# Kernel tuning notes

Measured on AMD Instinct MI355X. Metric: run time of the kernel, lower is better.

The kernel has to match this reference:

```python
"""One inference step (DEPTH layers) of a Hymba-style hybrid decoder trunk serving a prompt group and a sample group with the same weights.

Layer: n = RMSNorm(x); one combined input projection n @ w_in whose 2560 columns are partitioned into
  attention head group: q, k, v (8 heads x 64)  and  RG-LRU channel group: x_rnn (512), gate (512).
  Mixer B: causal dilated sliding-window attention, every head runs 3 (window, dilation) branches
    (128,1), (512,4), (2048,16) over keys gathered by stride (distances 0, d, 2d, ..., window),
    T5 relative-position bias (32 log buckets, shared table); branches merged by softmax denominators.
  Mixer A: width-4 causal depthwise conv -> RG-LRU (block-diagonal gates, c = 8), times GeLU(gate).
  Per-group RMSNorm, concat [attn | rnn] -> w_out, residual add; RMSNorm -> squared-ReLU MLP -> residual add.
Final RMSNorm.

Inputs: x_prompt (BATCH, SEQ, D_MODEL); x_sample (DEC_BATCH, DEC_SEQ, D_MODEL);
  cache_k, cache_v (DEPTH, DEC_BATCH, min(2048, PAST_LEN), 8, 64): K/V of the last min(2048, PAST_LEN) past positions, oldest first;
  state_conv (DEPTH, DEC_BATCH, 3, 512): last 3 conv input rows; state_h (DEPTH, DEC_BATCH, 512): RG-LRU state.
Output tuple:
  y_prompt (BATCH, SEQ, D_MODEL), y_sample (DEC_BATCH, DEC_SEQ, D_MODEL),
  new_k_prompt, new_v_prompt (DEPTH, BATCH, min(2048, SEQ), 8, 64)  last window rows of the prompt,
  new_conv_prompt (DEPTH, BATCH, 3, 512), new_h_prompt (DEPTH, BATCH, 512),
  new_k_sample, new_v_sample (DEPTH, DEC_BATCH, DEC_SEQ, 8, 64)  rows appended to the window buffer,
  new_conv_sample (DEPTH, DEC_BATCH, 3, 512), new_h_sample (DEPTH, DEC_BATCH, 512).
"""
import math
import jax, jax.numpy as jnp
from jax import lax

D_MODEL = 1024
BATCH = 16
SEQ = 2048
DEPTH = 1
DEC_BATCH = 128
DEC_SEQ = 8
PAST_LEN = 8192

MIX_WIDTH = D_MODEL
ATT_WIDTH = MIX_WIDTH // 2
LRU_WIDTH = MIX_WIDTH - ATT_WIDTH
HEAD_DIM = 64
N_ATT_HEADS = ATT_WIDTH // HEAD_DIM
N_LRU_BLOCKS = 8
LRU_BLOCK = LRU_WIDTH // N_LRU_BLOCKS
CONV_WIDTH = 4
LRU_C = 8.0
D_FF = 4 * D_MODEL
DILATED_CONFIGS = ((128, 1), (512, 4), (2048, 16))
WIN_MAX = max(w for w, _ in DILATED_CONFIGS)
N_BUCKETS = 32
BUCKET_MAX_DIST = WIN_MAX
NORM_EPS = 1e-6
NEG_INF = -1e30
IN_COLS = 3 * ATT_WIDTH + 2 * LRU_WIDTH


def rms_norm(x, g):
    x32 = x.astype(jnp.float32)
    y = x32 * lax.rsqrt(jnp.mean(x32 * x32, axis=-1, keepdims=True) + NORM_EPS)
    return (y * g.astype(jnp.float32)).astype(x.dtype)


def t5_bucket(dist):
    max_exact = N_BUCKETS // 2
    d_f = jnp.maximum(dist, max_exact).astype(jnp.float32)
    large = max_exact + (jnp.log(d_f / max_exact) / math.log(BUCKET_MAX_DIST / max_exact)
                         * (N_BUCKETS - max_exact)).astype(jnp.int32)
    large = jnp.minimum(large, N_BUCKETS - 1)
    return jnp.where(dist < max_exact, dist, large)


def branch_bias(rel_bias, dilation, span):
    dist = jnp.arange(span + 1, dtype=jnp.int32) * dilation
    return rel_bias[t5_bucket(dist)].astype(jnp.float32).T


def dilated_branch_prompt(q, k, v, bias, dilation, span):
    b, s, h, dh = q.shape
    L = s // dilation
    blk = span
    nb = -(-L // blk)
    lp = nb * blk

    def to_sub(t):
        t = t.reshape(b, L, dilation, h, dh).transpose(0, 2, 3, 1, 4)
        t = jnp.pad(t, ((0, 0), (0, 0), (0, 0), (0, lp - L), (0, 0)))
        return t.reshape(b, dilation, h, nb, blk, dh)

    def with_prev(t):
        prev = jnp.pad(t, ((0, 0), (0, 0), (0, 0), (1, 0), (0, 0), (0, 0)))[:, :, :, :-1]
        return jnp.concatenate([prev, t], axis=4)

    qb = to_sub(q)
    kk = with_prev(to_sub(k))
    vv = with_prev(to_sub(v))
    qi = jnp.arange(blk)[:, None]
    ki = jnp.arange(2 * blk)[None, :]
    rel = blk + qi - ki
    in_band = (rel >= 0) & (rel <= span)
    first_blk = (jnp.arange(nb)[:, None, None] == 0) & (ki[None] < blk)
    mask = in_band[None] & ~first_blk
    bias_m = bias[:, jnp.clip(rel, 0, span)]
    logits = jnp.einsum('bchnqd,bchnkd->bchnqk', qb, kk).astype(jnp.float32) * (dh ** -0.5)
    logits = logits + bias_m[None, None, :, None]
    logits = jnp.where(mask[None, None, None], logits, NEG_INF)
    m = jnp.max(logits, axis=-1, keepdims=True)
    p = jnp.exp(logits - m)
    den = jnp.sum(p, axis=-1, keepdims=True)
    o = jnp.einsum('bchnqk,bchnkd->bchnqd', p, vv.astype(jnp.float32)) / den
    lse = (m + jnp.log(den))[..., 0]
    o = o.reshape(b, dilation, h, lp, dh)[:, :, :, :L].transpose(0, 3, 1, 2, 4).reshape(b, s, h, dh)
    lse = lse.reshape(b, dilation, h, lp)[:, :, :, :L].transpose(0, 3, 1, 2).reshape(b, s, h)
    return o, lse


def dilated_branch_sample(q, k_all, v_all, bias, dilation, span, n_buf):
    t, dh = q.shape[1], q.shape[3]
    idx = n_buf + jnp.arange(t)[:, None] - dilation * jnp.arange(span + 1)[None, :]
    valid = idx >= 0
    idx = jnp.maximum(idx, 0)
    kg = k_all[:, idx]
    vg = v_all[:, idx]
    logits = jnp.einsum('bthd,btjhd->bthj', q, kg).astype(jnp.float32) * (dh ** -0.5)
    logits = logits + bias[None, None]
    logits = jnp.where(valid[None, :, None, :], logits, NEG_INF)
    m = jnp.max(logits, axis=-1, keepdims=True)
    p = jnp.exp(logits - m)
    den = jnp.sum(p, axis=-1, keepdims=True)
    o = jnp.einsum('bthj,btjhd->bthd', p, vg.astype(jnp.float32)) / den[..., 0][..., None]
    lse = (m + jnp.log(den))[..., 0]
    return o, lse


def combine_branches(outs, lses):
    w = jax.nn.softmax(jnp.stack(lses, axis=0), axis=0)
    return jnp.einsum('gbth,gbthd->bthd', w, jnp.stack(outs, axis=0))


def causal_conv(x, buf, w, b):
    t = x.shape[1]
    xp = jnp.concatenate([buf.astype(x.dtype), x], axis=1)
    y = b
    for j in range(CONV_WIDTH):
        y = y + w[j] * xp[:, j:j + t]
    return y, xp[:, xp.shape[1] - (CONV_WIDTH - 1):]


def rg_lru(xc, h0, wa, ba, wx, bx, lam):
    b, t, c = xc.shape
    x32 = xc.astype(jnp.float32)
    xb = x32.reshape(b, t, N_LRU_BLOCKS, LRU_BLOCK)
    r = jax.nn.sigmoid(jnp.einsum('btgi,gio->btgo', xb, wa) + ba).reshape(b, t, c)
    gi = jax.nn.sigmoid(jnp.einsum('btgi,gio->btgo', xb, wx) + bx).reshape(b, t, c)
    log_a = -LRU_C * r * jax.nn.softplus(-lam.astype(jnp.float32))
    a = jnp.exp(log_a)
    u = jnp.sqrt(-jnp.expm1(2.0 * log_a)) * (gi * x32)

    def step(h, au):
        a_t, u_t = au
        h = a_t * h + u_t
        return h, h

    h_last, hs = lax.scan(step, h0.astype(jnp.float32), (a.transpose(1, 0, 2), u.transpose(1, 0, 2)))
    return hs.transpose(1, 0, 2), h_last


def hybrid_layer(x, conv_buf, h0, k_buf, v_buf, norm1_g, w_in, rel_bias, conv_w, conv_b,
                 gate_a_w, gate_a_b, gate_x_w, gate_x_b, lru_lambda, att_out_g, rnn_out_g,
                 w_out, norm2_g, w_mlp_in, w_mlp_out):
    b, t, _ = x.shape
    n = rms_norm(x, norm1_g)
    proj = n @ w_in
    q, k, v, xr, gr = jnp.split(
        proj, [ATT_WIDTH, 2 * ATT_WIDTH, 3 * ATT_WIDTH, 3 * ATT_WIDTH + LRU_WIDTH], axis=-1)
    q = q.reshape(b, t, N_ATT_HEADS, HEAD_DIM)
    k = k.reshape(b, t, N_ATT_HEADS, HEAD_DIM)
    v = v.reshape(b, t, N_ATT_HEADS, HEAD_DIM)

    outs, lses = [], []
    if k_buf is None:
        for (win, dil) in DILATED_CONFIGS:
            span = win // dil
            o, l = dilated_branch_prompt(q, k, v, branch_bias(rel_bias, dil, span), dil, span)
            outs.append(o)
            lses.append(l)
        keep = min(WIN_MAX, t)
        new_k, new_v = k[:, t - keep:], v[:, t - keep:]
        conv_buf = jnp.zeros((b, CONV_WIDTH - 1, LRU_WIDTH), x.dtype)
        h0 = jnp.zeros((b, LRU_WIDTH), jnp.float32)
        state_dtype = x.dtype
    else:
        n_buf = k_buf.shape[1]
        k_all = jnp.concatenate([k_buf.astype(k.dtype), k], axis=1)
        v_all = jnp.concatenate([v_buf.astype(v.dtype), v], axis=1)
        for (win, dil) in DILATED_CONFIGS:
            span = win // dil
            o, l = dilated_branch_sample(q, k_all, v_all, branch_bias(rel_bias, dil, span), dil, span, n_buf)
            outs.append(o)
            lses.append(l)
        new_k, new_v = k, v
        state_dtype = h0.dtype
    att = combine_branches(outs, lses).astype(x.dtype).reshape(b, t, ATT_WIDTH)

    xc, new_conv = causal_conv(xr, conv_buf, conv_w, conv_b)
    hs, h_last = rg_lru(xc, h0, gate_a_w, gate_a_b, gate_x_w, gate_x_b, lru_lambda)
    rnn = (hs * jax.nn.gelu(gr.astype(jnp.float32))).astype(x.dtype)

    mixed = jnp.concatenate([rms_norm(att, att_out_g), rms_norm(rnn, rnn_out_g)], axis=-1)
    x = x + mixed @ w_out
    hmid = rms_norm(x, norm2_g) @ w_mlp_in
    x = x + jnp.square(jax.nn.relu(hmid)) @ w_mlp_out
    return x, new_k, new_v, new_conv, h_last.astype(state_dtype)


def setup_inputs(seed: int = 0) -> dict:
    key = jax.random.key(seed)
    ks = jax.random.split(key, 24)
    n_buf = min(WIN_MAX, PAST_LEN)

    def nrm(k, shape, scale):
        return jax.random.normal(k, shape, jnp.float32) * scale

    a0 = jax.random.uniform(ks[14], (DEPTH, LRU_WIDTH), jnp.float32, 0.9, 0.999)
    s0 = a0 ** (1.0 / LRU_C)
    lru_lambda = jnp.log(s0) - jnp.log1p(-s0)
    return {
        "x_prompt": nrm(ks[0], (BATCH, SEQ, D_MODEL), 1.0),
        "x_sample": nrm(ks[1], (DEC_BATCH, DEC_SEQ, D_MODEL), 1.0),
        "cache_k": nrm(ks[2], (DEPTH, DEC_BATCH, n_buf, N_ATT_HEADS, HEAD_DIM), 1.0),
        "cache_v": nrm(ks[3], (DEPTH, DEC_BATCH, n_buf, N_ATT_HEADS, HEAD_DIM), 1.0),
        "state_conv": nrm(ks[4], (DEPTH, DEC_BATCH, CONV_WIDTH - 1, LRU_WIDTH), 1.0),
        "state_h": nrm(ks[5], (DEPTH, DEC_BATCH, LRU_WIDTH), 0.5),
        "norm1_g": 1.0 + nrm(ks[6], (DEPTH, D_MODEL), 0.02),
        "w_in": nrm(ks[7], (DEPTH, D_MODEL, IN_COLS), D_MODEL ** -0.5),
        "rel_bias": nrm(ks[8], (N_BUCKETS, N_ATT_HEADS), 0.5),
        "conv_w": nrm(ks[9], (DEPTH, CONV_WIDTH, LRU_WIDTH), CONV_WIDTH ** -0.5),
        "conv_b": nrm(ks[10], (DEPTH, LRU_WIDTH), 0.02),
        "gate_a_w": nrm(ks[11], (DEPTH, N_LRU_BLOCKS, LRU_BLOCK, LRU_BLOCK), LRU_BLOCK ** -0.5),
        "gate_a_b": nrm(ks[12], (DEPTH, N_LRU_BLOCKS, LRU_BLOCK), 0.02),
        "gate_x_w": nrm(ks[13], (DEPTH, N_LRU_BLOCKS, LRU_BLOCK, LRU_BLOCK), LRU_BLOCK ** -0.5),
        "gate_x_b": nrm(ks[15], (DEPTH, N_LRU_BLOCKS, LRU_BLOCK), 0.02),
        "lru_lambda": lru_lambda,
        "att_out_g": 1.0 + nrm(ks[16], (DEPTH, ATT_WIDTH), 0.02),
        "rnn_out_g": 1.0 + nrm(ks[17], (DEPTH, LRU_WIDTH), 0.02),
        "w_out": nrm(ks[18], (DEPTH, MIX_WIDTH, D_MODEL), MIX_WIDTH ** -0.5),
        "norm2_g": 1.0 + nrm(ks[19], (DEPTH, D_MODEL), 0.02),
        "w_mlp_in": nrm(ks[20], (DEPTH, D_MODEL, D_FF), D_MODEL ** -0.5),
        "w_mlp_out": nrm(ks[21], (DEPTH, D_FF, D_MODEL), D_FF ** -0.5),
        "final_g": 1.0 + nrm(ks[22], (D_MODEL,), 0.02),
    }


def reference(x_prompt, x_sample, cache_k, cache_v, state_conv, state_h, norm1_g, w_in, rel_bias,
              conv_w, conv_b, gate_a_w, gate_a_b, gate_x_w, gate_x_b, lru_lambda, att_out_g,
              rnn_out_g, w_out, norm2_g, w_mlp_in, w_mlp_out, final_g):
    xp, xs = x_prompt, x_sample
    kp_l, vp_l, cp_l, hp_l = [], [], [], []
    ks_l, vs_l, cs_l, hs_l = [], [], [], []
    for l in range(DEPTH):
        w = (norm1_g[l], w_in[l], rel_bias, conv_w[l], conv_b[l], gate_a_w[l], gate_a_b[l],
             gate_x_w[l], gate_x_b[l], lru_lambda[l], att_out_g[l], rnn_out_g[l], w_out[l],
             norm2_g[l], w_mlp_in[l], w_mlp_out[l])
        xp, kp, vp, cp, hp = hybrid_layer(xp, None, None, None, None, *w)
        xs, kn, vn, cn, hn = hybrid_layer(xs, state_conv[l], state_h[l], cache_k[l], cache_v[l], *w)
        kp_l.append(kp)
        vp_l.append(vp)
        cp_l.append(cp)
        hp_l.append(hp)
        ks_l.append(kn)
        vs_l.append(vn)
        cs_l.append(cn)
        hs_l.append(hn)
    y_prompt = rms_norm(xp, final_g)
    y_sample = rms_norm(xs, final_g)
    return (y_prompt, y_sample,
            jnp.stack(kp_l), jnp.stack(vp_l), jnp.stack(cp_l), jnp.stack(hp_l),
            jnp.stack(ks_l), jnp.stack(vs_l), jnp.stack(cs_l), jnp.stack(hs_l))
```

## Files before the change

kernel.hip:

```cpp
#include <hip/hip_runtime.h>
#include <cstdio>
#include <cstdint>

constexpr int DM = 1024, NB = 16, SEQ = 2048, DECB = 128, DECT = 8, NH = 8, HD = 64, ATT = 512, LRU = 512, FF = 4096, NIN = 2560;
constexpr int MP = NB * SEQ;
constexpr int MS = DECB * DECT;
constexpr int MT = MP + MS;
constexpr int NCACHE = 2048;
constexpr float NORM_EPS = 1e-6f;
constexpr float NEGV = -1e30f;
constexpr float LOG2E = 1.4426950408889634f;
constexpr float QSCALE = 0.125f * LOG2E;
constexpr size_t OFF_Y = 0;
constexpr size_t OFF_NKP = (size_t)MT * DM;
constexpr size_t OFF_NVP = OFF_NKP + (size_t)MP * ATT;
constexpr size_t OFF_NCP = OFF_NVP + (size_t)MP * ATT;
constexpr size_t OFF_NHP = OFF_NCP + (size_t)NB * 3 * LRU;
constexpr size_t OFF_NKS = OFF_NHP + (size_t)NB * LRU;
constexpr size_t OFF_NVS = OFF_NKS + (size_t)MS * ATT;
constexpr size_t OFF_NCS = OFF_NVS + (size_t)MS * ATT;
constexpr size_t OFF_NHS = OFF_NCS + (size_t)DECB * 3 * LRU;
constexpr size_t OUT_TOTAL = OFF_NHS + (size_t)DECB * LRU;
static_assert(OUT_TOTAL == 69500928, "output size");

namespace pg8 {
#define PG8_LAS __attribute__((address_space(3)))
typedef unsigned short bf16_t;
typedef short bf16x8 __attribute__((ext_vector_type(8)));
typedef float f32x4 __attribute__((ext_vector_type(4)));
typedef unsigned u32x4 __attribute__((ext_vector_type(4)));
constexpr int BM = 256, BK = 64, HALF = 128, HTB = HALF * BK * 2  , STAGE_BYTES = 8 * HTB, NXCD = 8, WGM = 8;

__host__ __device__ __forceinline__ int lds_byte(int r, int c) { const int st = (r >> 4) * 2 + (c >> 5), rr = r & 15, cc = c & 31, ob = rr * 64 + cc * 2; return st * 1024 + (ob ^ (((ob >> 9) & 1) << 5)); }
__host__ __device__ __forceinline__ void stage_rc(int b, int& R, int& C) { const int st = b / 1024, sb = b % 1024, swz = sb ^ (((sb >> 9) & 1) << 5); R = (st >> 1) * 16 + swz / 64; C = (st & 1) * 32 + (swz % 64) / 2; }
__host__ __device__ __forceinline__ int perm32(int rho) { const int n = rho >> 4, i = rho & 15; return 8 * (i >> 2) + 4 * n + (i & 3); }

struct Unit { int pm, pn; int ko = 0; };
struct Gemm { const bf16_t* A; const bf16_t* Bt; int M, N, K; int ld = 0; };

struct StaticOrder {
    int nM, nN, nwg, G, c;
    __host__ __device__ void init(int M, int N, int G_, int c_) { nM = M / BM; nN = N / BM; nwg = nM * nN; G = G_; c = c_; }
    __host__ __device__ bool next(int i, Unit& u) const {
        const long L = (long)i * G + c; if (L >= nwg) return false;
        int wgid = (int)L; { const int q = nwg / NXCD, r = nwg % NXCD, xcd = wgid % NXCD, off = wgid / NXCD; wgid = (xcd < r ? xcd * (q + 1) : r * (q + 1) + (xcd - r) * q) + off; }
        const int nig = WGM * nN, gid = wgid / nig, fm = gid * WGM, gsz = (nM - fm) < WGM ? (nM - fm) : WGM;
        u.pm = fm + ((wgid % nig) % gsz); u.pn = (wgid % nig) / gsz; return true;
    }
    __device__ __forceinline__ void a_ready(const Unit&) const {}
    __device__ __forceinline__ void done(const Unit&) const {}
};

__device__ __forceinline__ unsigned cvt_pk_bf16(float lo, float hi) { unsigned r; asm volatile("v_cvt_pk_bf16_f32 %0, %1, %2" : "=v"(r) : "v"(lo), "v"(hi)); return r; }
__device__ __forceinline__ u32x4 pack8(const f32x4 v0, const f32x4 v1) { u32x4 w; w.x = cvt_pk_bf16(v0[0], v0[1]); w.y = cvt_pk_bf16(v0[2], v0[3]); w.z = cvt_pk_bf16(v1[0], v1[1]); w.w = cvt_pk_bf16(v1[2], v1[3]); return w; }

struct EpiInProj {
    static constexpr bool PERM = true, AFTER_DRAIN = false;
    bf16_t* proj; float* out; float qscale;
    __device__ __forceinline__ void operator()(const f32x4 (&acc)[2][2][4][2], const Unit& u, int wr, int wc, int fr, int fq) const {
        const int row0 = u.pm * BM + wr * 64 + fr, col0 = u.pn * BM + wc * 32 + 8 * fq;
        const int kind = u.pn >> 1;
        const float sc = (kind == 0) ? qscale : 1.f;
        float* fdst = nullptr;
        if (kind == 1 || kind == 2) {
            const bool smp = u.pm >= (MP / BM);
            const size_t off = smp ? (kind == 1 ? OFF_NKS : OFF_NVS) : (kind == 1 ? OFF_NKP : OFF_NVP);
            const int frow = smp ? row0 - MP : row0;
            fdst = out + off + (size_t)frow * ATT + (col0 - kind * ATT);
        }
#pragma unroll
        for (int ai = 0; ai < 2; ++ai)
#pragma unroll
            for (int m = 0; m < 4; ++m) { bf16_t* rowp = proj + (size_t)(row0 + ai * HALF + m * 16) * NIN + col0;
#pragma unroll
                for (int bj = 0; bj < 2; ++bj) { const f32x4 v0 = acc[ai][bj][m][0] * sc, v1 = acc[ai][bj][m][1] * sc;
                    *(u32x4*)(rowp + bj * HALF) = pack8(v0, v1);
                    if (fdst) { float* fp = fdst + (size_t)(ai * HALF + m * 16) * ATT + bj * HALF; __builtin_nontemporal_store(v0, (f32x4*)fp); __builtin_nontemporal_store(v1, (f32x4*)(fp + 4)); } } }
    }
};
struct EpiWout {
    static constexpr bool PERM = true, AFTER_DRAIN = false;
    const float* xp; const float* xs; bf16_t* x1b; float* ss1;
    __device__ __forceinline__ void operator()(const f32x4 (&acc)[2][2][4][2], const Unit& u, int wr, int wc, int fr, int fq) const {
        const int row0 = u.pm * BM + wr * 64 + fr, col0 = u.pn * BM + wc * 32 + 8 * fq;
        const float* xin = (u.pm >= (MP / BM)) ? xs + (size_t)(row0 - MP) * DM : xp + (size_t)row0 * DM;
#pragma unroll
        for (int ai = 0; ai < 2; ++ai)
#pragma unroll
            for (int m = 0; m < 4; ++m) { const int dr = ai * HALF + m * 16; const float* xr = xin + (size_t)dr * DM + col0; bf16_t* br = x1b + (size_t)(row0 + dr) * DM + col0;
                float ss = 0.f;
#pragma unroll
                for (int bj = 0; bj < 2; ++bj) { const f32x4 a0 = *(const f32x4*)(xr + bj * HALF), a1 = *(const f32x4*)(xr + bj * HALF + 4);
                    const f32x4 v0 = acc[ai][bj][m][0] + a0, v1 = acc[ai][bj][m][1] + a1;
                    *(u32x4*)(br + bj * HALF) = pack8(v0, v1);
                    ss += (v0[0] * v0[0] + v0[1] * v0[1]) + (v0[2] * v0[2] + v0[3] * v0[3]) + (v1[0] * v1[0] + v1[1] * v1[1]) + (v1[2] * v1[2] + v1[3] * v1[3]); }
                ss += __shfl_xor(ss, 16); ss += __shfl_xor(ss, 32);
                if (fq == 0) ss1[(size_t)(row0 + dr) * 16 + u.pn * 4 + wc] = ss; }
    }
};
struct EpiUp {
    static constexpr bool PERM = true, AFTER_DRAIN = false;
    bf16_t* hb; const float* ss1;
    __device__ __forceinline__ void operator()(const f32x4 (&acc)[2][2][4][2], const Unit& u, int wr, int wc, int fr, int fq) const {
        const int row0 = u.pm * BM + wr * 64 + fr, col0 = u.pn * BM + wc * 32 + 8 * fq;
        float rs2[2];
#pragma unroll
        for (int t = 0; t < 2; ++t) { const int r = row0 + (fq >> 1) * HALF + (2 * (fq & 1) + t) * 16; const f32x4* sp = (const f32x4*)(ss1 + (size_t)r * 16);
            const f32x4 s0 = sp[0], s1 = sp[1], s2 = sp[2], s3 = sp[3]; const f32x4 s = (s0 + s1) + (s2 + s3);
            rs2[t] = 1.0f / sqrtf(((s[0] + s[1]) + (s[2] + s[3])) * (1.0f / DM) + NORM_EPS); }
        float rstd[8];
#pragma unroll
        for (int e = 0; e < 8; ++e) rstd[e] = __shfl((e & 1) ? rs2[1] : rs2[0], (e >> 1) * 16 + fr);
#pragma unroll
        for (int ai = 0; ai < 2; ++ai)
#pragma unroll
            for (int m = 0; m < 4; ++m) { bf16_t* rowp = hb + (size_t)(row0 + ai * HALF + m * 16) * FF + col0; const float rs = rstd[ai * 4 + m];
#pragma unroll
                for (int bj = 0; bj < 2; ++bj) { f32x4 v0 = acc[ai][bj][m][0] * rs, v1 = acc[ai][bj][m][1] * rs;
#pragma unroll
                    for (int i = 0; i < 4; ++i) { const float a = fmaxf(v0[i], 0.f), b = fmaxf(v1[i], 0.f); v0[i] = a * a; v1[i] = b * b; }
                    *(u32x4*)(rowp + bj * HALF) = pack8(v0, v1); } }
    }
};
struct EpiDown {
    static constexpr bool PERM = true, AFTER_DRAIN = false;
    bf16_t* xb;
    __device__ __forceinline__ void operator()(const f32x4 (&acc)[2][2][4][2], const Unit& u, int wr, int wc, int fr, int fq) const {
        const int row0 = u.pm * BM + wr * 64 + fr, col0 = u.pn * BM + wc * 32 + 8 * fq;
#pragma unroll
        for (int ai = 0; ai < 2; ++ai)
#pragma unroll
            for (int m = 0; m < 4; ++m) { bf16_t* yr = xb + (size_t)(row0 + ai * HALF + m * 16) * DM + col0;
#pragma unroll
                for (int bj = 0; bj < 2; ++bj) { const u32x4 w = *(const u32x4*)(yr + bj * HALF);
                    const f32x4 a0 = {__uint_as_float(w.x << 16), __uint_as_float(w.x & 0xffff0000u), __uint_as_float(w.y << 16), __uint_as_float(w.y & 0xffff0000u)};
                    const f32x4 a1 = {__uint_as_float(w.z << 16), __uint_as_float(w.z & 0xffff0000u), __uint_as_float(w.w << 16), __uint_as_float(w.w & 0xffff0000u)};
                    *(u32x4*)(yr + bj * HALF) = pack8(acc[ai][bj][m][0] + a0, acc[ai][bj][m][1] + a1); } }
    }
};

struct EpiSlab {
    static constexpr bool PERM = false, AFTER_DRAIN = false;
    float* slab;
    __device__ __forceinline__ void operator()(const f32x4 (&acc)[2][2][4][2], const Unit& u, int wr, int wc, int fr, int fq) const {
        const int row0 = (u.pm - MP / BM) * BM + wr * 64 + fr, col0 = u.pn * BM + wc * 32 + 4 * fq;
        float* base = slab + (size_t)(u.ko >> 8) * MS * DM;
#pragma unroll
        for (int ai = 0; ai < 2; ++ai)
#pragma unroll
            for (int m = 0; m < 4; ++m) { float* yr = base + (size_t)(row0 + ai * HALF + m * 16) * DM + col0;
#pragma unroll
                for (int bj = 0; bj < 2; ++bj) { *(f32x4*)(yr + bj * HALF) = acc[ai][bj][m][0]; *(f32x4*)(yr + bj * HALF + 16) = acc[ai][bj][m][1]; } }
    }
};
struct SplitKOrder {
    int G, c, KS;
    __device__ __forceinline__ bool next(int i, Unit& u) const { const int L = i * G + c; if (L >= 16 * KS) return false; u.pn = L & 3; u.ko = ((L >> 2) % KS) * 256; u.pm = MP / BM + L / (4 * KS); return true; }
    __device__ __forceinline__ void a_ready(const Unit&) const {}
    __device__ __forceinline__ void done(const Unit&) const {}
};

template <class Epi, class Sched, bool ALIGN_EPI = false, bool SP2 = false>
__device__ __forceinline__ void gemm_phase(PG8_LAS unsigned char* lds, const Gemm g, const Sched& S, const Epi& E) {
    int tid_ = threadIdx.x; asm volatile("" : "+v"(tid_));
    const int tid = tid_, wid = __builtin_amdgcn_readfirstlane(tid >> 6), lane = tid & 63, wr = wid >> 2, wc = wid & 3, fr = lane & 15, fq = lane >> 4;
    const int nt = g.K / BK, K = g.ld ? g.ld : g.K;
    unsigned voffA[2], voffB[2];
#pragma unroll
    for (int i = 0; i < 2; ++i) { int R, C; stage_rc(tid * 16 + i * 8192, R, C); const int Rb = Epi::PERM ? ((R & ~31) + perm32(R & 31)) : R;
        voffA[i] = (unsigned)(R * K + C) * 2u; voffB[i] = (unsigned)(Rb * K + C) * 2u; }
    const size_t kstep = (size_t)(BK * 2);
    const size_t hstep = (size_t)HALF * K * 2;
    const size_t tstep = 2 * hstep;
    const unsigned ldsw = (unsigned)wid * 1024u;
    const int aoff = lds_byte(wr * 64 + fr, fq * 8), boff = lds_byte(wc * 32 + fr, fq * 8);
#define PG8_SA(b, h) (((b) * 2 + (h)) * HTB)
#define PG8_SB(b, h) ((4 + (b) * 2 + (h)) * HTB)
#define PG8_STAGE(bufoff, gbase, voff) do { _Pragma("unroll") for (int _i = 0; _i < 2; ++_i) \
        __builtin_amdgcn_global_load_lds((const unsigned*)((const char*)(gbase) + (voff)[_i]), (PG8_LAS unsigned*)(lds + (bufoff) + ldsw + _i * 8192), 16, 0, 0); } while (0)
#define PG8_LDA(dst, b, h) do { _Pragma("unroll") for (int m = 0; m < 4; ++m) _Pragma("unroll") for (int k = 0; k < 2; ++k) dst[m][k] = *(const PG8_LAS bf16x8*)(lds + PG8_SA(b, h) + aoff + m * 2048 + k * 1024); } while (0)
#define PG8_LDB(dst, b, h) do { _Pragma("unroll") for (int n = 0; n < 2; ++n) _Pragma("unroll") for (int k = 0; k < 2; ++k) dst[n][k] = *(const PG8_LAS bf16x8*)(lds + PG8_SB(b, h) + boff + n * 2048 + k * 1024); } while (0)
#define PG8_MMA(ai, bj, At, Bt) do { __builtin_amdgcn_s_setprio(1); _Pragma("unroll") for (int m = 0; m < 4; ++m) _Pragma("unroll") for (int n = 0; n < 2; ++n) _Pragma("unroll") for (int k = 0; k < 2; ++k) \
        acc[ai][bj][m][n] = __builtin_amdgcn_mfma_f32_16x16x32_bf16(Bt[n][k], At[m][k], acc[ai][bj][m][n], 0, 0, 0); __builtin_amdgcn_s_setprio(0); } while (0)
#define PG8_WAIT_V(n) asm volatile("s_waitcnt vmcnt(" #n ")" ::: "memory")
#define PG8_WAIT_L(n) asm volatile("s_waitcnt lgkmcnt(" #n ")" ::: "memory")
#define PG8_BAR __builtin_amdgcn_s_barrier()
#define PG8_SCHED __builtin_amdgcn_sched_barrier(0)
    Unit cur, nxt; int ui = 0;
    if (!S.next(0, cur)) return;
    f32x4 acc[2][2][4][2];
#pragma unroll
    for (int a = 0; a < 2; ++a)
#pragma unroll
        for (int b = 0; b < 2; ++b)
#pragma unroll
            for (int m = 0; m < 4; ++m)
#pragma unroll
                for (int n = 0; n < 2; ++n) acc[a][b][m][n] = (f32x4){0.f, 0.f, 0.f, 0.f};
    bf16x8 At[4][2], B0[2][2], B1[2][2];
    const char* cA = (const char*)g.A + (size_t)cur.pm * tstep + (size_t)cur.ko * 2; const char* cB = (const char*)g.Bt + (size_t)cur.pn * tstep + (size_t)cur.ko * 2;
    S.a_ready(cur);
    if constexpr (SP2) {
        PG8_STAGE(PG8_SB(0, 0), cB, voffB); PG8_STAGE(PG8_SB(0, 1), cB + hstep, voffB); PG8_STAGE(PG8_SA(0, 0), cA, voffA); PG8_STAGE(PG8_SA(0, 1), cA + hstep, voffA);
        if (wr == 1) PG8_BAR;
        PG8_WAIT_V(2); PG8_BAR;
        PG8_STAGE(PG8_SB(1, 0), cB + kstep, voffB); PG8_STAGE(PG8_SA(1, 0), cA + kstep, voffA); PG8_STAGE(PG8_SB(1, 1), cB + hstep + kstep, voffB);
        PG8_WAIT_V(6); PG8_BAR;
    } else {
        PG8_STAGE(PG8_SB(0, 0), cB, voffB); PG8_STAGE(PG8_SA(0, 0), cA, voffA); PG8_STAGE(PG8_SB(0, 1), cB + hstep, voffB); PG8_STAGE(PG8_SA(0, 1), cA + hstep, voffA);
        if (wr == 1) PG8_BAR;
        PG8_WAIT_V(4); PG8_BAR;
        PG8_STAGE(PG8_SB(1, 0), cB + kstep, voffB); PG8_STAGE(PG8_SA(1, 0), cA + kstep, voffA); PG8_STAGE(PG8_SB(1, 1), cB + hstep + kstep, voffB);
        PG8_WAIT_V(6); PG8_BAR;
    }
    for (;;) {
        const bool has_next = S.next(ui + 1, nxt);
        const char* nA = has_next ? (const char*)g.A + (size_t)nxt.pm * tstep + (size_t)nxt.ko * 2 : cA; const char* nB = has_next ? (const char*)g.Bt + (size_t)nxt.pn * tstep + (size_t)nxt.ko * 2 : cB;
        for (int t = 0; t < nt; t += 2) {
            const bool last = (t == nt - 2);
            const char* a1 = cA + (size_t)(t + 1) * kstep;
            const char* a2 = last ? nA : cA + (size_t)(t + 2) * kstep; const char* b2 = last ? nB : cB + (size_t)(t + 2) * kstep;
            const char* a3 = a2 + kstep; const char* b3 = b2 + kstep;
            if (last && has_next) S.a_ready(nxt);
            if constexpr (SP2) {
            PG8_LDB(B0, 0, 0); PG8_LDB(B1, 0, 1); PG8_SCHED; PG8_LDA(At, 0, 0); PG8_STAGE(PG8_SA(1, 1), a1 + hstep, voffA);
            PG8_WAIT_V(8); PG8_WAIT_L(0); PG8_BAR; PG8_MMA(0, 0, At, B0); PG8_MMA(0, 1, At, B1); PG8_BAR; PG8_SCHED;
            PG8_LDA(At, 0, 1); PG8_STAGE(PG8_SB(0, 0), b2, voffB); PG8_STAGE(PG8_SB(0, 1), b2 + hstep, voffB); PG8_STAGE(PG8_SA(0, 0), a2, voffA);
            PG8_WAIT_V(8); PG8_WAIT_L(0); PG8_BAR; PG8_MMA(1, 0, At, B0); PG8_MMA(1, 1, At, B1); PG8_BAR; PG8_SCHED;
            PG8_LDB(B0, 1, 0); PG8_LDB(B1, 1, 1); PG8_SCHED; PG8_LDA(At, 1, 0); PG8_STAGE(PG8_SA(0, 1), a2 + hstep, voffA);
            PG8_WAIT_V(8); PG8_WAIT_L(0); PG8_BAR; PG8_MMA(0, 0, At, B0); PG8_MMA(0, 1, At, B1); PG8_BAR; PG8_SCHED;
            PG8_LDA(At, 1, 1); PG8_STAGE(PG8_SB(1, 0), b3, voffB); PG8_STAGE(PG8_SB(1, 1), b3 + hstep, voffB); PG8_STAGE(PG8_SA(1, 0), a3, voffA);
            PG8_WAIT_V(8); PG8_WAIT_L(0); PG8_BAR; PG8_MMA(1, 0, At, B0); PG8_MMA(1, 1, At, B1); PG8_BAR; PG8_SCHED;
            } else {
            PG8_LDB(B0, 0, 0); PG8_SCHED; PG8_LDA(At, 0, 0); PG8_STAGE(PG8_SA(1, 1), a1 + hstep, voffA);
            PG8_WAIT_L(8); PG8_BAR; PG8_WAIT_L(0); PG8_MMA(0, 0, At, B0); PG8_BAR; PG8_SCHED;
            PG8_LDB(B1, 0, 1); PG8_STAGE(PG8_SB(0, 0), b2, voffB);
            PG8_BAR; PG8_WAIT_L(0); PG8_MMA(0, 1, At, B1); PG8_BAR;
            PG8_LDA(At, 0, 1); PG8_STAGE(PG8_SA(0, 0), a2, voffA);
            PG8_BAR; PG8_WAIT_L(0); PG8_MMA(1, 0, At, B0); PG8_BAR; PG8_SCHED;
            PG8_STAGE(PG8_SB(0, 1), b2 + hstep, voffB);
            PG8_WAIT_V(6); PG8_BAR; PG8_MMA(1, 1, At, B1); PG8_BAR;
            PG8_LDB(B0, 1, 0); PG8_SCHED; PG8_LDA(At, 1, 0); PG8_STAGE(PG8_SA(0, 1), a2 + hstep, voffA);
            PG8_WAIT_L(8); PG8_BAR; PG8_WAIT_L(0); PG8_MMA(0, 0, At, B0); PG8_BAR; PG8_SCHED;
            PG8_LDB(B1, 1, 1); PG8_STAGE(PG8_SB(1, 0), b3, voffB);
            PG8_BAR; PG8_WAIT_L(0); PG8_MMA(0, 1, At, B1); PG8_BAR;
            PG8_LDA(At, 1, 1); PG8_STAGE(PG8_SA(1, 0), a3, voffA);
            PG8_BAR; PG8_WAIT_L(0); PG8_MMA(1, 0, At, B0); PG8_BAR; PG8_SCHED;
            PG8_STAGE(PG8_SB(1, 1), b3 + hstep, voffB);
            PG8_WAIT_V(6); PG8_BAR; PG8_MMA(1, 1, At, B1); PG8_BAR;
            }
        }
        if constexpr (ALIGN_EPI) { if (wr == 0) PG8_BAR; }
        if constexpr (!Epi::AFTER_DRAIN) { E(acc, cur, wr, wc, fr, fq); S.done(cur); }
        if (!has_next) break;
#pragma unroll
        for (int a = 0; a < 2; ++a)
#pragma unroll
            for (int b = 0; b < 2; ++b)
#pragma unroll
                for (int m = 0; m < 4; ++m)
#pragma unroll
                    for (int n = 0; n < 2; ++n) acc[a][b][m][n] = (f32x4){0.f, 0.f, 0.f, 0.f};
        cur = nxt; cA = nA; cB = nB; ++ui;
        if constexpr (ALIGN_EPI) { if (wr == 1) PG8_BAR; }
    }
    PG8_WAIT_V(0);
    if constexpr (!ALIGN_EPI) { if (wr == 0) PG8_BAR; }
    PG8_BAR;
    if constexpr (Epi::AFTER_DRAIN) { E.fused(acc, cur, wr, wc, fr, fq, lds, wid, lane); S.done(cur); }
#undef PG8_SA
#undef PG8_SB
#undef PG8_STAGE
#undef PG8_LDA
#undef PG8_LDB
#undef PG8_MMA
#undef PG8_WAIT_V
#undef PG8_WAIT_L
#undef PG8_BAR
#undef PG8_SCHED
}
}

constexpr size_t MiB = 1u << 20;
constexpr size_t WS_CTL = 0, CTL_ZERO_BYTES = 64 * 1024;
constexpr size_t WS_WIN = 1 * MiB;
constexpr size_t WS_WOUT = 8 * MiB;
constexpr size_t WS_W1 = 10 * MiB;
constexpr size_t WS_W2 = 18 * MiB;
constexpr size_t WS_GW = 26 * MiB;
constexpr size_t WS_SS1 = 27 * MiB;
constexpr size_t WS_SUMA = 30 * MiB, WS_SUMH = 31 * MiB;
constexpr size_t WS_LSE = 32 * MiB;
constexpr size_t WS_LSES = 36 * MiB;
constexpr size_t WS_OBS = 37 * MiB;
constexpr size_t WS_XRS = 43 * MiB;
constexpr size_t WS_XN = 64 * MiB;
constexpr size_t WS_PROJ = 132 * MiB;
constexpr size_t WS_OB = 300 * MiB;
constexpr size_t WS_MIXED = 400 * MiB;
constexpr size_t WS_X1B = 468 * MiB;
constexpr size_t WS_HB = 536 * MiB;
constexpr size_t WS_Y2 = 804 * MiB;
constexpr size_t WS_SLAB = 840 * MiB;
constexpr size_t WS_END = 904 * MiB;
static_assert(WS_WIN + (size_t)NIN * DM * 2 <= WS_WOUT && WS_SS1 + (size_t)MT * 16 * 4 <= WS_SUMA && WS_LSE + (size_t)3 * MT * 8 * 4 <= WS_LSES && WS_OBS + (size_t)4 * MS * 512 * 2 <= WS_XN, "ws map 1");
static_assert(WS_XN + (size_t)MT * DM * 2 <= WS_PROJ && WS_PROJ + (size_t)MT * NIN * 2 <= WS_OB && WS_OB + (size_t)3 * MT * 512 * 2 <= WS_MIXED && WS_MIXED + (size_t)MT * DM * 2 <= WS_X1B && WS_X1B + (size_t)MT * DM * 2 <= WS_HB && WS_HB + (size_t)MT * FF * 2 <= WS_Y2 && WS_Y2 + (size_t)MT * LRU * 2 <= WS_SLAB && WS_SLAB + (size_t)16 * MS * DM * 4 <= WS_END, "ws map 2");
constexpr int CW_BAR = 4096;

constexpr int RING_OFF = 0, RING_BYTES = 131072;
constexpr int LDSCTL_OFF = RING_BYTES, MISC_OFF = LDSCTL_OFF + 320;
constexpr int GWL_OFF = LDSCTL_OFF + 1024;
constexpr int HAL_OFF = GWL_OFF + 16384;
constexpr int LDS_BYTES = HAL_OFF + 8192;
constexpr int BT_OFF = 0;
constexpr int TS_OFF = 18432;
constexpr int TS_STRIDE = 2112;
constexpr int CW_OFF = TS_OFF + 8 * TS_STRIDE * 4;
constexpr int CB_OFF = CW_OFF + 8192;
constexpr int STG_OFF = CB_OFF + 2048;
static_assert(STG_OFF + 8 * 4096 <= RING_BYTES, "P2 LDS scratch");

#define GAS __attribute__((address_space(1)))
#define LAS __attribute__((address_space(3)))
typedef unsigned short bf16;
typedef unsigned v4u __attribute__((ext_vector_type(4)));
typedef unsigned v2u __attribute__((ext_vector_type(2)));
typedef float f32x4 __attribute__((ext_vector_type(4)));
typedef float f32x16 __attribute__((ext_vector_type(16)));
typedef short bf16x8 __attribute__((ext_vector_type(8)));
typedef GAS unsigned gu32;
#define RLX_AGENT __ATOMIC_RELAXED, __HIP_MEMORY_SCOPE_AGENT
#define LDS_WAIT() asm volatile("s_waitcnt lgkmcnt(0)" ::: "memory")
#define VM_WAIT() asm volatile("s_waitcnt vmcnt(0)" ::: "memory")
#define MFMA32(a, b, c) __builtin_amdgcn_mfma_f32_32x32x16_bf16((a), (b), (c), 0, 0, 0)
__device__ __forceinline__ unsigned cvtpk(float lo, float hi) { typedef float f2_t __attribute__((ext_vector_type(2))); typedef __bf16 b2_t __attribute__((ext_vector_type(2))); f2_t v = {lo, hi}; b2_t b = __builtin_convertvector(v, b2_t); return __builtin_bit_cast(unsigned, b); }
__device__ __forceinline__ float bflo(unsigned w) { return __uint_as_float(w << 16); }
__device__ __forceinline__ float bfhi(unsigned w) { return __uint_as_float(w & 0xffff0000u); }
__device__ __forceinline__ bf16x8 pack8f(const f32x4 a, const f32x4 b) { v4u p; p.x = cvtpk(a[0], a[1]); p.y = cvtpk(a[2], a[3]); p.z = cvtpk(b[0], b[1]); p.w = cvtpk(b[2], b[3]); return __builtin_bit_cast(bf16x8, p); }
template <int S> __device__ __forceinline__ bf16x8 pack_step(const f32x16& x) { v4u p; p.x = cvtpk(x[8 * S], x[8 * S + 1]); p.y = cvtpk(x[8 * S + 2], x[8 * S + 3]); p.z = cvtpk(x[8 * S + 4], x[8 * S + 5]); p.w = cvtpk(x[8 * S + 6], x[8 * S + 7]); return __builtin_bit_cast(bf16x8, p); }
__device__ __forceinline__ float lo_half(float x) { auto rr = __builtin_amdgcn_permlane32_swap(__float_as_uint(x), __float_as_uint(x), false, false); return __uint_as_float(rr[0]); }
__device__ __forceinline__ float hi_half(float x) { auto rr = __builtin_amdgcn_permlane32_swap(__float_as_uint(x), __float_as_uint(x), false, false); return __uint_as_float(rr[1]); }
__device__ __forceinline__ float ex2(float x) { return __builtin_amdgcn_exp2f(x); }
__device__ __forceinline__ f32x16 zero16() { f32x16 z;
#pragma unroll
    for (int i = 0; i < 16; ++i) z[i] = 0.f; return z; }
__device__ __forceinline__ bf16x8 make_E(int s, int lane) { const int kk = (lane & 31) - 16 * s - 8 * (lane >> 5); bf16x8 e;
#pragma unroll
    for (int i = 0; i < 8; ++i) e[i] = (i == kk) ? (short)0x3F80 : (short)0; return e; }
__device__ __forceinline__ bf16x8 make_F(int s, int lane) { const int j = lane & 31, hb = lane >> 5; const bool on = ((j >> 4) == s) && (((j >> 2) & 1) == hb); const int kk = ((j >> 3) & 1) * 4 + (j & 3); bf16x8 e;
#pragma unroll
    for (int i = 0; i < 8; ++i) e[i] = (on && i == kk) ? (short)0x3F80 : (short)0; return e; }
__device__ __forceinline__ float wave_sum(float v) {
#pragma unroll
    for (int o = 1; o < 64; o <<= 1) v += __shfl_xor(v, o);
    return v;
}
__device__ __forceinline__ int t5_bucket(int dist) {
    if (dist < 16) return dist;
    const float df = (float)dist;
    int large = 16 + (int)(logf(df / 16.0f) / 4.852030263919617f * 16.0f);
    return large < 31 ? large : 31;
}

typedef short v4i16_t __attribute__((ext_vector_type(4)));
__device__ __forceinline__ bf16x8 vt_frag(const LAS unsigned char* img, int s, int nb, int lane) {
    const int hi = lane >> 5, a = (lane >> 4) & 1, q = (lane & 15) >> 2, p = lane & 3;
    const int r0 = 16 * s + 4 * hi + q, c16 = 4 * nb + 2 * a + (p >> 1), sw = (r0 >> 1) & 7;
    const LAS unsigned char* p0 = img + r0 * 128 + 16 * (c16 ^ sw) + 8 * (p & 1);
    const LAS unsigned char* p1 = img + (r0 + 8) * 128 + 16 * (c16 ^ sw ^ 4) + 8 * (p & 1);
    const v4i16_t lo = __builtin_amdgcn_ds_read_tr16_b64_v4i16((LAS v4i16_t*)p0), hh = __builtin_amdgcn_ds_read_tr16_b64_v4i16((LAS v4i16_t*)p1);
    return __builtin_shufflevector(lo, hh, 0, 1, 2, 3, 4, 5, 6, 7);
}
#define XB_TMO      128
#define XB_XCNT(j)  (256  + 64 * (j))
#define XB_XSUB(j)  (1280 + 64 * (j))
#define XB_XGEN(j)  (2304 + 64 * (j))
#define XB_TOP      3328
#define XB_TOPGEN   3392
#define XCD_BAR_WORDS 3456
#define XB_SPIN_CAP (1u << 18)

__device__ __forceinline__ unsigned xb_ld(unsigned* p)              { return __hip_atomic_load(p, __ATOMIC_RELAXED, __HIP_MEMORY_SCOPE_AGENT); }
__device__ __forceinline__ unsigned xb_add(unsigned* p, unsigned v) { return __hip_atomic_fetch_add(p, v, __ATOMIC_RELAXED, __HIP_MEMORY_SCOPE_AGENT); }
__device__ __forceinline__ unsigned xb_xcc_id() { return (unsigned)__builtin_amdgcn_s_getreg((3 << 11) | 20) & 0xFu; }
#define XB_SPIN(cond, bar) do { unsigned _sp = 0; while (cond) { __builtin_amdgcn_s_sleep(1); \
    if ((++_sp & 255u) == 0u) { if (xb_ld(&(bar)[XB_TMO])) break; if (_sp > XB_SPIN_CAP) { atomicAdd(&(bar)[XB_TMO], 1u); break; } } } } while (0)

struct XcdBarrier {
    unsigned* bar; unsigned x;
    volatile LAS unsigned* st;
};

__device__ __forceinline__ XcdBarrier xcd_barrier_post(unsigned* bar, volatile LAS unsigned* st) {
    XcdBarrier b; b.bar = bar; b.x = xb_xcc_id(); b.st = st;
    if (threadIdx.x == 0) (void)xb_add(&bar[XB_XCNT(b.x)], 1u);
    return b;
}
__device__ __forceinline__ void xcd_barrier_complete(unsigned* bar, unsigned x, unsigned& nloc, unsigned& nx) {
    const unsigned G = gridDim.x * gridDim.y * gridDim.z;
    unsigned sum, cnt, mine, sp = 0u;
    for (;;) {
        sum = 0u; cnt = 0u; mine = 0u;
#pragma unroll
        for (unsigned j = 0; j < 16; ++j) { const unsigned c = xb_ld(&bar[XB_XCNT(j)]); sum += c; cnt += (c > 0u) ? 1u : 0u; mine = (j == x) ? c : mine; }
        if (sum == G) break;
        __builtin_amdgcn_s_sleep(1);
        if ((++sp & 255u) == 0u) { if (xb_ld(&bar[XB_TMO])) break; if (sp > XB_SPIN_CAP) { atomicAdd(&bar[XB_TMO], 1u); break; } }
    }
    nloc = mine > 0u ? mine : 1u; nx = cnt > 0u ? cnt : 1u;
}

__device__ __forceinline__ void xcd_barrier(const XcdBarrier& b) {
    asm volatile("s_waitcnt vmcnt(0)" ::: "memory");
    __syncthreads();
    if (threadIdx.x == 0) {
        unsigned* bar = b.bar;
        __builtin_amdgcn_s_waitcnt(0);
        unsigned nloc = b.st[0], nx = b.st[1];
        if (nloc == 0u) { xcd_barrier_complete(bar, b.x, nloc, nx); b.st[0] = nloc; b.st[1] = nx; }
        const unsigned old = xb_add(&bar[XB_XSUB(b.x)], 1u);
        const unsigned gen = old / nloc;
        if (old + 1u == (gen + 1u) * nloc) {
            __builtin_amdgcn_fence(__ATOMIC_RELEASE, "agent");
            asm volatile("s_waitcnt vmcnt(0)" ::: "memory");
            const unsigned og = xb_add(&bar[XB_TOP], 1u);
            const unsigned tg = og / nx;
            if (og + 1u == (tg + 1u) * nx) xb_add(&bar[XB_TOPGEN], 1u);
            else XB_SPIN(xb_ld(&bar[XB_TOPGEN]) == tg, bar);
            __builtin_amdgcn_fence(__ATOMIC_ACQUIRE, "agent");
            xb_add(&bar[XB_XGEN(b.x)], 1u);
            asm volatile("s_waitcnt vmcnt(0)" ::: "memory");
        } else {
            XB_SPIN(xb_ld(&bar[XB_XGEN(b.x)]) == gen, bar);
            __builtin_amdgcn_fence(__ATOMIC_ACQUIRE, "agent");
            asm volatile("s_waitcnt vmcnt(0)" ::: "memory");
        }
    }
    __syncthreads();
}

__device__ __forceinline__ void p0_transpose_item(const float* W, const float* gain, int K, int N, bf16* WT, LAS float* scr, int item, int lane) {
    const int nblk = N / 32, kb = item / nblk, nb = item % nblk, k0 = 64 * kb, n0 = 32 * nb;
    const GAS float* wp = (const GAS float*)W + (size_t)(k0 + (lane >> 5)) * N + n0 + (lane & 31);
    float v[32];
#pragma unroll
    for (int i = 0; i < 32; ++i) v[i] = __builtin_nontemporal_load(wp + (size_t)(2 * i) * N);
    if (gain) {
#pragma unroll
        for (int i = 0; i < 32; ++i) v[i] *= ((const GAS float*)gain)[k0 + 2 * i + (lane >> 5)];
    }
#pragma unroll
    for (int i = 0; i < 32; ++i) scr[(2 * i + (lane >> 5)) * 33 + (lane & 31)] = v[i];
    LDS_WAIT(); asm volatile("" ::: "memory");
    const int c = lane & 7;
#pragma unroll
    for (int j = 0; j < 4; ++j) { const int n = (lane >> 3) + 8 * j; const LAS float* s = scr + (8 * c) * 33 + n;
        v4u o; o.x = cvtpk(s[0 * 33], s[1 * 33]); o.y = cvtpk(s[2 * 33], s[3 * 33]); o.z = cvtpk(s[4 * 33], s[5 * 33]); o.w = cvtpk(s[6 * 33], s[7 * 33]);
        *(GAS v4u*)(WT + (size_t)(n0 + n) * K + k0 + 8 * c) = o; }
    LDS_WAIT(); asm volatile("" ::: "memory");
}
template <int NR>
__device__ __forceinline__ void rms_rows_to_bf16(const float* xp, const float* xs, const float* g, bf16* xn, int m0, int stride, int lane) {
    f32x4 v[NR][4];
#pragma unroll
    for (int r = 0; r < NR; ++r) { const int m = m0 + r * stride; const int mc = m < MT ? m : MT - 1;
        const GAS f32x4* xr = (const GAS f32x4*)(mc < MP ? xp + (size_t)mc * DM : xs + (size_t)(mc - MP) * DM) + lane;
#pragma unroll
        for (int j = 0; j < 4; ++j) v[r][j] = __builtin_nontemporal_load(xr + 64 * j); }
    const GAS f32x4* gr = (const GAS f32x4*)g + lane;
    f32x4 gg[4];
#pragma unroll
    for (int j = 0; j < 4; ++j) gg[j] = gr[64 * j];
#pragma unroll
    for (int r = 0; r < NR; ++r) { const int m = m0 + r * stride;
        float s = 0.f;
#pragma unroll
        for (int j = 0; j < 4; ++j) s += (v[r][j].x * v[r][j].x + v[r][j].y * v[r][j].y) + (v[r][j].z * v[r][j].z + v[r][j].w * v[r][j].w);
        const float rstd = 1.0f / sqrtf(wave_sum(s) * (1.f / DM) + NORM_EPS);
        if (m < MT) { GAS v2u* o8 = (GAS v2u*)(xn + (size_t)m * DM) + lane;
#pragma unroll
            for (int j = 0; j < 4; ++j) { v2u w; w.x = cvtpk(v[r][j].x * rstd * gg[j].x, v[r][j].y * rstd * gg[j].y); w.y = cvtpk(v[r][j].z * rstd * gg[j].z, v[r][j].w * rstd * gg[j].w); o8[64 * j] = w; } } }
}

__device__ __forceinline__ void build_tables(LAS unsigned char* lds, const float* rel_bias, const float* conv_w, const float* conv_b, const bf16* gw, int g, int tid) {
    LAS float* bt = (LAS float*)(lds + BT_OFF);
    for (int i = tid; i < 3 * 8 * 192; i += 512) { const int g = i / 1536, h = (i / 192) & 7, idx = i % 192, j = idx - 31; const int dil = g == 0 ? 1 : (g == 1 ? 4 : 16);
        bt[i] = (j >= 0 && j <= 128) ? rel_bias[t5_bucket(j * dil) * 8 + h] * LOG2E : NEGV; }
    LAS float* ts = (LAS float*)(lds + TS_OFF);
    for (int i = tid; i < 8 * TS_STRIDE; i += 512) { const int h = i / TS_STRIDE, idx = i % TS_STRIDE, dl = idx - 8; float v = NEGV;
        if (dl >= 0 && dl <= 2055) { const int m = (dl <= 128 ? 1 : 0) + (((dl & 3) == 0 && dl <= 512) ? 1 : 0) + (((dl & 15) == 0 && dl <= 2048) ? 1 : 0);
            if (m > 0) v = (m == 1 ? 0.f : (m == 2 ? 1.f : 1.5849625007211562f)) + rel_bias[t5_bucket(dl) * 8 + h] * LOG2E; }
        ts[i] = v; }
    LAS float* cw = (LAS float*)(lds + CW_OFF);
    for (int i = tid; i < 4 * 512; i += 512) cw[i] = conv_w[i];
    LAS float* cb = (LAS float*)(lds + CB_OFF);
    for (int i = tid; i < 512; i += 512) cb[i] = conv_b[i];
    for (int i = tid; i < 1024; i += 512) { const int mat = i >> 9, orow = (i >> 3) & 63, chn = i & 7;
        const v4u v = *(const GAS v4u*)((const GAS bf16*)gw + ((size_t)(mat * 8 + g) * 64 + orow) * 64 + chn * 8);
        *(LAS v4u*)(lds + GWL_OFF + mat * 8192 + orow * 128 + 16 * (chn ^ ((orow >> 1) & 7))) = v; }
}

template <int NT>
__device__ __forceinline__ void pa_body(const GAS bf16* proj, GAS bf16* po, GAS float* plse, const LAS float* tb0, LAS unsigned char* stg, int rowq, unsigned offk0, unsigned ostep, unsigned ostepq, int lane, const bf16x8 E0, const bf16x8 E1) {
    const int hi = lane >> 5, kv = lane & 31;
    bf16x8 qf[4];
    { const GAS bf16* pq = proj + (size_t)rowq * NIN + hi * 8;
#pragma unroll
      for (int ks = 0; ks < 4; ++ks) qf[ks] = *(const GAS bf16x8*)(pq + 16 * ks); }
    v4u kr[NT][4];
#pragma unroll
    for (int j = 0; j < NT; ++j)
#pragma unroll
        for (int i = 0; i < 4; ++i) { const int row = 8 * i + (lane >> 3); const unsigned ch = (unsigned)((lane & 7) ^ ((row >> 1) & 7));
            kr[j][i] = *(const GAS v4u*)(proj + (offk0 + (unsigned)j * ostep + (unsigned)i * (ostep >> 2) + 512u + 8u * ch)); }
    LAS unsigned char* wr = stg + 16 * lane;
    const LAS unsigned char* rd0 = stg + kv * 128;
    const int sw = (kv >> 1) & 7;
    const f32x16 zero = zero16();
    f32x16 p[NT];
#pragma unroll
    for (int j = 0; j < NT; ++j) {
#pragma unroll
        for (int i = 0; i < 4; ++i) *(LAS v4u*)(wr + i * 1024) = kr[j][i];
        f32x16 a = zero;
#pragma unroll
        for (int ks = 0; ks < 4; ++ks) a = MFMA32(*(const LAS bf16x8*)(rd0 + 16 * ((2 * ks + hi) ^ sw)), qf[ks], a);
        p[j] = a;
    }
    __builtin_amdgcn_sched_barrier(0);
    constexpr int NV1 = NT < 2 ? NT : 2;
    v4u vr[NT][4];
#pragma unroll
    for (int j = 0; j < NV1; ++j)
#pragma unroll
        for (int i = 0; i < 4; ++i) { const int row = 8 * i + (lane >> 3); const unsigned ch = (unsigned)((lane & 7) ^ ((row >> 1) & 7));
            vr[j][i] = *(const GAS v4u*)(proj + (offk0 + (unsigned)j * ostep + (unsigned)i * (ostep >> 2) + 1024u + 8u * ch)); }
    float m = NEGV;
#pragma unroll
    for (int j = 0; j < NT; ++j) { const LAS float* tb = tb0 - 32 * (j + 5 - NT);
#pragma unroll
        for (int r = 0; r < 16; ++r) { p[j][r] += tb[27 - ((r & 3) + 8 * (r >> 2))]; m = fmaxf(m, p[j][r]); } }
    m = fmaxf(lo_half(m), hi_half(m));
    float l = 0.f;
    bf16x8 pb[NT][2];
#pragma unroll
    for (int j = 0; j < NT; ++j) {
#pragma unroll
        for (int r = 0; r < 16; ++r) { const float e = ex2(p[j][r] - m); p[j][r] = e; l += e; }
        pb[j][0] = pack_step<0>(p[j]); pb[j][1] = pack_step<1>(p[j]);
    }
    l = lo_half(l) + hi_half(l);
    __builtin_amdgcn_sched_barrier(0);
#pragma unroll
    for (int j = NV1; j < NT; ++j)
#pragma unroll
        for (int i = 0; i < 4; ++i) { const int row = 8 * i + (lane >> 3); const unsigned ch = (unsigned)((lane & 7) ^ ((row >> 1) & 7));
            vr[j][i] = *(const GAS v4u*)(proj + (offk0 + (unsigned)j * ostep + (unsigned)i * (ostep >> 2) + 1024u + 8u * ch)); }
    f32x16 o0 = zero, o1 = zero;
#pragma unroll
    for (int j = 0; j < NT; ++j) {
#pragma unroll
        for (int i = 0; i < 4; ++i) *(LAS v4u*)(wr + i * 1024) = vr[j][i];
        const bf16x8 v0 = *(const LAS bf16x8*)(rd0 + 16 * ((0 + hi) ^ sw)), v1 = *(const LAS bf16x8*)(rd0 + 16 * ((2 + hi) ^ sw)), v2 = *(const LAS bf16x8*)(rd0 + 16 * ((4 + hi) ^ sw)), v3 = *(const LAS bf16x8*)(rd0 + 16 * ((6 + hi) ^ sw));
        f32x16 x0 = MFMA32(v0, E0, zero); x0 = MFMA32(v1, E1, x0);
        f32x16 x1 = MFMA32(v2, E0, zero); x1 = MFMA32(v3, E1, x1);
        o0 = MFMA32(pack_step<0>(x0), pb[j][0], o0); o1 = MFMA32(pack_step<0>(x1), pb[j][0], o1);
        o0 = MFMA32(pack_step<1>(x0), pb[j][1], o0); o1 = MFMA32(pack_step<1>(x1), pb[j][1], o1);
    }
    const float inv = __builtin_amdgcn_rcpf(l);
    { LAS unsigned char* wq = stg + kv * 128 + 8 * hi;
#pragma unroll
      for (int rg = 0; rg < 4; ++rg) {
        v2u w0, w1;
        w0.x = cvtpk(o0[4 * rg] * inv, o0[4 * rg + 1] * inv); w0.y = cvtpk(o0[4 * rg + 2] * inv, o0[4 * rg + 3] * inv);
        w1.x = cvtpk(o1[4 * rg] * inv, o1[4 * rg + 1] * inv); w1.y = cvtpk(o1[4 * rg + 2] * inv, o1[4 * rg + 3] * inv);
        *(LAS v2u*)(wq + 16 * (rg ^ sw)) = w0; *(LAS v2u*)(wq + 16 * ((4 + rg) ^ sw)) = w1;
      } }
#pragma unroll
    for (int i = 0; i < 4; ++i) { const int row = 8 * i + (lane >> 3); const unsigned ch = (unsigned)((lane & 7) ^ ((row >> 1) & 7));
        const v4u v = *(const LAS v4u*)(stg + i * 1024 + 16 * lane);
        *(GAS v4u*)(po + ((unsigned)i * ostepq + 8u * ch)) = v; }
    if (hi == 0) *plse = m + log2f(l);
}
__device__ __forceinline__ void pa_task(const bf16* proj, bf16* ob, float* lse, const LAS float* btab, LAS unsigned char* stg, int id, int lane_in, const int DUMMY = 0) {
    int lane = lane_in; asm volatile("" : "+v"(lane));
    const bf16x8 E0 = make_E(0, lane), E1 = make_E(1, lane);
    const int g = id >> 13, rem = id & 8191, bh = rem >> 6, k64 = (rem + 21 * (id >> 11)) & 63, b = bh >> 3, h = bh & 7;
    int d, c, ti;
    if (g == 0) { d = 1; c = 0; ti = k64; } else if (g == 1) { d = 4; c = k64 >> 4; ti = k64 & 15; } else { d = 16; c = k64 >> 2; ti = k64 & 3; }
    const int q = lane & 31, hi = lane >> 5, i0 = ti * 32;
    const int nt = ti < 4 ? ti + 1 : 5;
    int rowq = b * SEQ + d * (i0 + q) + c;
    int rowk0 = b * SEQ + d * (i0 - 32 * (nt - 1) + (lane >> 3)) + c;
    int dd = d;
    if (DUMMY == 1) { rowq &= 63; rowk0 &= 63; dd = 0; }
    const GAS bf16* pj = (const GAS bf16*)proj + h * 64;
    const int rowq8 = (DUMMY == 1) ? ((lane >> 3) & 63) : b * SEQ + d * (i0 + (lane >> 3)) + c;
    GAS bf16* po = (GAS bf16*)ob + ((size_t)g * MT + rowq8) * ATT + h * 64;
    GAS float* pl = (GAS float*)lse + ((size_t)g * MT + rowq) * 8 + h;
    const LAS float* tb0 = btab + (g * 8 + h) * 192 + (159 - 27 + q - 4 * hi);
    const unsigned ostepq = (unsigned)(8 * dd) * (unsigned)ATT;
    const unsigned offk0 = (unsigned)rowk0 * (unsigned)NIN, ostep = (unsigned)(32 * dd) * (unsigned)NIN;
    if (nt == 5) pa_body<5>(pj, po, pl, tb0, stg, rowq, offk0, ostep, ostepq, lane, E0, E1);
    else if (nt == 4) pa_body<4>(pj, po, pl, tb0, stg, rowq, offk0, ostep, ostepq, lane, E0, E1);
    else if (nt == 3) pa_body<3>(pj, po, pl, tb0, stg, rowq, offk0, ostep, ostepq, lane, E0, E1);
    else if (nt == 2) pa_body<2>(pj, po, pl, tb0, stg, rowq, offk0, ostep, ostepq, lane, E0, E1);
    else pa_body<1>(pj, po, pl, tb0, stg, rowq, offk0, ostep, ostepq, lane, E0, E1);
}

struct SaHalf { f32x4 x[8]; };
__device__ __forceinline__ void sa_load(SaHalf& t, const float* c, int b, int h, int tile, int lane) {
    const int pbase = tile < 24 ? 64 * tile : 1536 + 32 * (tile - 24), strd = tile < 24 ? 16 : 8;
    const GAS float* p0 = (const GAS float*)c + ((size_t)b * NCACHE * NH + h) * HD + 4 * (lane & 15);
#pragma unroll
    for (int i = 0; i < 8; ++i) { const int r = 4 * i + (lane >> 4); const int prow = pbase + strd * (r >> 3) + (r & 7);
        t.x[i] = __builtin_nontemporal_load((const GAS f32x4*)(p0 + (size_t)prow * (NH * HD))); }
}
__device__ __forceinline__ void sa_stage(const SaHalf& t, LAS unsigned char* stg, int lane, bf16x8 (&f)[4]) {
#pragma unroll
    for (int i = 0; i < 8; ++i) { const int r = 4 * i + (lane >> 4); v2u w; w.x = cvtpk(t.x[i][0], t.x[i][1]); w.y = cvtpk(t.x[i][2], t.x[i][3]);
        *(LAS v2u*)(stg + r * 128 + 16 * (((lane & 15) >> 1) ^ ((r >> 1) & 7)) + 8 * (lane & 1)) = w; }
    const int kv = lane & 31, hi = lane >> 5, sw = (kv >> 1) & 7;
#pragma unroll
    for (int ks = 0; ks < 4; ++ks) f[ks] = *(const LAS bf16x8*)(stg + kv * 128 + 16 * ((2 * ks + hi) ^ sw));
}
__device__ __forceinline__ void sa_step(const bf16x8 (&kf)[4], const bf16x8 (&vf)[4], const bf16x8 (&qf)[4], const LAS float* ts, int dbase, int strd, float& m, float& l, f32x16& o0, f32x16& o1, const bf16x8 E0, const bf16x8 E1) {
    const f32x16 zero = zero16();
    f32x16 a = zero;
#pragma unroll
    for (int ks = 0; ks < 4; ++ks) a = MFMA32(kf[ks], qf[ks], a);
#pragma unroll
    for (int r = 0; r < 16; ++r) { int dl = dbase - strd * (r >> 2) - (r & 3); dl = dl < -1 ? -1 : dl; a[r] += ts[dl]; }
    float mx = a[0];
#pragma unroll
    for (int r = 1; r < 16; ++r) mx = fmaxf(mx, a[r]);
    mx = fmaxf(lo_half(mx), hi_half(mx));
    const float mn = fmaxf(fmaxf(m, mx), -1e20f);
    const float sc = ex2(m - mn);
    float ls = 0.f;
#pragma unroll
    for (int r = 0; r < 16; ++r) { const float e = ex2(a[r] - mn); a[r] = e; ls += e; }
    ls = lo_half(ls) + hi_half(ls);
    l = l * sc + ls; m = mn;
#pragma unroll
    for (int r = 0; r < 16; ++r) { o0[r] *= sc; o1[r] *= sc; }
    f32x16 x0 = MFMA32(vf[0], E0, zero); x0 = MFMA32(vf[1], E1, x0);
    f32x16 x1 = MFMA32(vf[2], E0, zero); x1 = MFMA32(vf[3], E1, x1);
    { const bf16x8 pb = pack_step<0>(a); o0 = MFMA32(pack_step<0>(x0), pb, o0); o1 = MFMA32(pack_step<0>(x1), pb, o1); }
    { const bf16x8 pb = pack_step<1>(a); o0 = MFMA32(pack_step<1>(x0), pb, o0); o1 = MFMA32(pack_step<1>(x1), pb, o1); }
}
__device__ __forceinline__ void sa_task(const bf16* proj, const float* ck, const float* cv, bf16* obs, float* lses, const LAS float* tabS, LAS unsigned char* stg, int id, int lane_in) {
    int lane = lane_in; asm volatile("" : "+v"(lane));
    const bf16x8 E0 = make_E(0, lane), E1 = make_E(1, lane);
    const int h = id & 7, seg = (id >> 3) & 3, b = id >> 5;
    const int q = lane & 31, hi = lane >> 5, t = q & 7;
    const int rowq = MP + b * DECT + t;
    const GAS bf16* pq = (const GAS bf16*)proj + (size_t)rowq * NIN + h * 64 + hi * 8;
    bf16x8 qf[4];
#pragma unroll
    for (int ks = 0; ks < 4; ++ks) qf[ks] = *(const GAS bf16x8*)(pq + 16 * ks);
    const int T0 = seg == 0 ? 0 : 1 + 10 * seg, T1 = 11 + 10 * seg, T1c = T1 < 40 ? T1 : 40;
    float m = NEGV, l = 0.f; f32x16 o0 = zero16(), o1 = zero16();
    const LAS float* ts = tabS + h * TS_STRIDE + 8;
    SaHalf kx, vx;
    sa_load(kx, ck, b, h, T0, lane); sa_load(vx, cv, b, h, T0, lane);
#pragma unroll 1
    for (int tile = T0; tile < T1c; ++tile) {
        const int pbase = tile < 24 ? 64 * tile : 1536 + 32 * (tile - 24), strd = tile < 24 ? 16 : 8;
        bf16x8 kf[4], vf[4];
        sa_stage(kx, stg, lane, kf); sa_stage(vx, stg, lane, vf);
        __builtin_amdgcn_sched_barrier(0);
        { const int tn = tile + 1 < T1c ? tile + 1 : tile; sa_load(kx, ck, b, h, tn, lane); sa_load(vx, cv, b, h, tn, lane); }
        __builtin_amdgcn_sched_barrier(0);
        sa_step(kf, vf, qf, ts, NCACHE + t - pbase - 4 * hi, strd, m, l, o0, o1, E0, E1);
    }
    if (T1 > 40) {
        const int rk = MP + b * DECT + (q & 7);
        const GAS bf16* pk = (const GAS bf16*)proj + (size_t)rk * NIN + 512 + h * 64 + hi * 8;
        bf16x8 kf[4], vf[4];
#pragma unroll
        for (int ks = 0; ks < 4; ++ks) { kf[ks] = *(const GAS bf16x8*)(pk + 16 * ks); vf[ks] = *(const GAS bf16x8*)(pk + 512 + 16 * ks); }
        sa_step(kf, vf, qf, ts, NCACHE + t - 2048 - 4 * hi, 8, m, l, o0, o1, E0, E1);
    }
    if (q < 8) {
        const float ll = fmaxf(l, 1e-30f), inv = 1.0f / ll;
        GAS bf16* po = (GAS bf16*)obs + ((size_t)seg * MS + b * DECT + t) * ATT + h * 64 + 4 * hi;
#pragma unroll
        for (int rg = 0; rg < 4; ++rg) {
            v2u w0, w1;
            w0.x = cvtpk(o0[4 * rg] * inv, o0[4 * rg + 1] * inv); w0.y = cvtpk(o0[4 * rg + 2] * inv, o0[4 * rg + 3] * inv);
            w1.x = cvtpk(o1[4 * rg] * inv, o1[4 * rg + 1] * inv); w1.y = cvtpk(o1[4 * rg + 2] * inv, o1[4 * rg + 3] * inv);
            *(GAS v2u*)(po + 8 * rg) = w0; *(GAS v2u*)(po + 32 + 8 * rg) = w1;
        }
        if (hi == 0) ((GAS float*)lses)[((size_t)seg * MS + b * DECT + t) * 8 + h] = m + log2f(ll);
    }
}

struct RgIo { const bf16* proj; const unsigned char* wsb; const float* sh; const float* gab; const float* gxb; const float* lam; const bf16* gw; bf16* mixed; bf16* y2; float* suma; float* sumh; float* out; };
struct RgX { v4u x[4][4]; bf16x8 g[4]; };
template <bool SAMPLE, int PART>
__device__ __forceinline__ void rg_xload(RgX& X, const unsigned char* wsb, int rowbase, int tt0, int bs0, int g, int lane) {
    const int tok = lane & 31, hi = lane >> 5;
    const int tq = SAMPLE ? (tok & 7) : (tt0 + tok);
    const GAS unsigned char* pb = (const GAS unsigned char*)wsb;
    const unsigned o0 = (unsigned)WS_PROJ + ((unsigned)(rowbase + tok) * (unsigned)NIN + (unsigned)(1536 + g * 64 + hi * 8)) * 2u;
    const unsigned os = (unsigned)WS_XRS + ((unsigned)((SAMPLE ? bs0 + (tok >> 3) : DECB) * 3) * (unsigned)LRU + (unsigned)(g * 64 + hi * 8)) * 2u;
#pragma unroll
    for (int j = (PART == 0 ? 0 : 3); j < (PART == 0 ? 3 : 4); ++j) { const int tj = tq - 3 + j; const unsigned oj = tj >= 0 ? o0 - (unsigned)((3 - j) * NIN * 2) : os + (unsigned)((3 + tj) * LRU * 2);
#pragma unroll
        for (int ks = 0; ks < 4; ++ks) X.x[ks][j] = *(const GAS v4u*)(pb + (oj + 32u * ks)); }
    if (PART == 1) {
#pragma unroll
        for (int ks = 0; ks < 4; ++ks) X.g[ks] = *(const GAS bf16x8*)(pb + (o0 + 1024u + 32u * ks));
    }
}
__device__ __forceinline__ void rg_conv(const RgX& X, int g, int lane, const LAS float* cw, const LAS float* cb, bf16x8 (&af)[4]) {
    const int hi = lane >> 5;
#pragma unroll
    for (int ks = 0; ks < 4; ++ks) {
        const int cg = g * 64 + 16 * ks + 8 * hi;
        f32x4 a0 = *(const LAS f32x4*)(cb + cg), a1 = *(const LAS f32x4*)(cb + cg + 4);
#pragma unroll
        for (int j = 0; j < 4; ++j) {
            const v4u xw = X.x[ks][j];
            const f32x4 x0 = (f32x4){bflo(xw.x), bfhi(xw.x), bflo(xw.y), bfhi(xw.y)}, x1 = (f32x4){bflo(xw.z), bfhi(xw.z), bflo(xw.w), bfhi(xw.w)};
            const f32x4 w0 = *(const LAS f32x4*)(cw + j * 512 + cg), w1 = *(const LAS f32x4*)(cw + j * 512 + cg + 4);
            a0 += w0 * x0; a1 += w1 * x1;
        }
        af[ks] = pack8f(a0, a1);
        __builtin_amdgcn_sched_barrier(0);
    }
}
struct RgConst { float ba, bx, clam; };
__device__ __forceinline__ RgConst rg_load_consts(const RgIo& io, int g, int nb, int lane) {
    RgConst rc; const int ch = g * 64 + 32 * nb + (lane & 31); rc.ba = ((const GAS float*)io.gab)[ch]; rc.bx = ((const GAS float*)io.gxb)[ch];
    rc.clam = -8.0f * log1pf(expf(-((const GAS float*)io.lam)[ch])) * LOG2E;
    return rc;
}
template <bool SAMPLE, int NB>
__device__ __forceinline__ void rgc_block(const RgIo& io, const LAS unsigned char* gwl, const bf16x8 (&af)[4], const bf16x8 gf0, const bf16x8 gf1, int g, int bs0, int lane,
                                          const bf16x8 E0, const bf16x8 E1, const bf16x8 F0, const bf16x8 F1, const RgConst rc, float& ch_, float& cp_, f32x16& Z1, f32x16& Z2) {
    const int hi = lane >> 5, cl = lane & 31, ch = g * 64 + 32 * NB + cl;
    const f32x16 zero = zero16();
    f32x16 R = zero, I = zero;
    { const int orow = 32 * NB + cl, sw = (orow >> 1) & 7; const LAS unsigned char* pa = gwl + orow * 128; const LAS unsigned char* px = pa + 8192;
#pragma unroll
      for (int ks = 0; ks < 4; ++ks) { const int pos = 16 * ((2 * ks + hi) ^ sw); R = MFMA32(af[ks], *(const LAS bf16x8*)(pa + pos), R); I = MFMA32(af[ks], *(const LAS bf16x8*)(px + pos), I); } }
    f32x16 XC = MFMA32(af[2 * NB], E0, zero); XC = MFMA32(af[2 * NB + 1], E1, XC);
    __builtin_amdgcn_sched_barrier(0);
    f32x16 A, U;
#pragma unroll
    for (int r = 0; r < 16; ++r) {
        const float rr = __builtin_amdgcn_rcpf(1.0f + ex2(-(R[r] + rc.ba) * LOG2E));
        const float ii = __builtin_amdgcn_rcpf(1.0f + ex2(-(I[r] + rc.bx) * LOG2E));
        const float a = ex2(rr * rc.clam);
        A[r] = a; U[r] = __builtin_amdgcn_sqrtf(__builtin_fmaf(-a, a, 1.0f)) * (ii * XC[r]);
    }
    __builtin_amdgcn_sched_barrier(0);
    f32x16 Gt = MFMA32(gf0, E0, zero); Gt = MFMA32(gf1, E1, Gt);
    f32x16 O1, O2;
#pragma unroll
    for (int grp = 0; grp < 4; ++grp) {
        if (SAMPLE) { ch_ = ((const GAS float*)io.sh)[(size_t)(bs0 + grp) * LRU + ch]; cp_ = 0.f; }
        float h0 = ch_, p0 = cp_, hv0[4], hv1[4], pv0[4], pv1[4];
#pragma unroll
        for (int kk = 0; kk < 4; ++kk) { h0 = A[4 * grp + kk] * h0 + U[4 * grp + kk]; p0 *= A[4 * grp + kk]; hv0[kk] = h0; pv0[kk] = p0; }
        float h1 = lo_half(h0), p1 = lo_half(p0);
#pragma unroll
        for (int kk = 0; kk < 4; ++kk) { h1 = A[4 * grp + kk] * h1 + U[4 * grp + kk]; p1 *= A[4 * grp + kk]; hv1[kk] = h1; pv1[kk] = p1; }
        ch_ = hi_half(h1); cp_ = hi_half(p1);
        if (SAMPLE) { if (hi == 0) ((GAS float*)io.out)[OFF_NHS + (size_t)(bs0 + grp) * LRU + ch] = ch_; }
#pragma unroll
        for (int kk = 0; kk < 4; ++kk) { const float x = Gt[4 * grp + kk];
            const float gl = x * __builtin_amdgcn_rcpf(1.0f + ex2(-2.3022081984f * (x + 0.044715f * x * x * x)));
            O1[4 * grp + kk] = (hi ? hv1[kk] : hv0[kk]) * gl; O2[4 * grp + kk] = (hi ? pv1[kk] : pv0[kk]) * gl; }
    }
    __builtin_amdgcn_sched_barrier(0);
    Z1 = MFMA32(pack_step<0>(O1), F0, zero); Z1 = MFMA32(pack_step<1>(O1), F1, Z1);
    Z2 = MFMA32(pack_step<0>(O2), F0, zero); Z2 = MFMA32(pack_step<1>(O2), F1, Z2);
}
template <int NB>
__device__ __forceinline__ void rgc_store(const RgIo& io, LAS unsigned char* stg, const f32x16& Z1, const f32x16& Z2, int g, int rowbase, int lane) {
    const int hi = lane >> 5, cl = lane & 31, sw = (cl >> 1) & 7;
    LAS unsigned char* wq = stg + cl * 128 + 8 * hi;
#pragma unroll
    for (int rg = 0; rg < 4; ++rg) { v2u w; w.x = cvtpk(Z1[4 * rg], Z1[4 * rg + 1]); w.y = cvtpk(Z1[4 * rg + 2], Z1[4 * rg + 3]); *(LAS v2u*)(wq + 16 * (rg ^ sw)) = w;
        v2u y; y.x = cvtpk(Z2[4 * rg], Z2[4 * rg + 1]); y.y = cvtpk(Z2[4 * rg + 2], Z2[4 * rg + 3]); *(LAS v2u*)(wq + 16 * ((4 + rg) ^ sw)) = y; }
    GAS bf16* p1 = (GAS bf16*)io.mixed + (ATT + g * 64 + 32 * NB); GAS bf16* p2 = (GAS bf16*)io.y2 + (g * 64 + 32 * NB);
#pragma unroll
    for (int i = 0; i < 4; ++i) { const int row = 8 * i + (lane >> 3); const int ch = (lane & 7) ^ ((row >> 1) & 7);
        const v4u v = *(const LAS v4u*)(stg + i * 1024 + 16 * lane);
        GAS bf16* dst = (ch < 4) ? p1 + ((unsigned)(rowbase + row) * (unsigned)DM + 8u * ch) : p2 + ((unsigned)(rowbase + row) * (unsigned)LRU + 8u * (ch - 4));
        *(GAS v4u*)dst = v; }
}
template <bool SAMPLE>
__device__ __forceinline__ void rgc_task(const RgIo& io, const LAS float* cw, const LAS float* cb, const LAS unsigned char* gwl, LAS unsigned char* stg, int g, int bc, int lane_in) {
    int lane = lane_in; asm volatile("" : "+v"(lane));
    const bf16x8 E0 = make_E(0, lane), E1 = make_E(1, lane), F0 = make_F(0, lane), F1 = make_F(1, lane);
    const int c = SAMPLE ? 0 : (bc & 15), bu = SAMPLE ? 0 : (bc >> 4);
    const int hi = lane >> 5, cl = lane & 31;
    const RgConst rc0 = rg_load_consts(io, g, 0, lane), rc1 = rg_load_consts(io, g, 1, lane);
    const int row0 = SAMPLE ? MP + bc * 32 : bu * SEQ + 128 * c;
    constexpr int NTL = SAMPLE ? 1 : 4;
    float ch0 = 0.f, ch1 = 0.f, cp0 = 1.f, cp1 = 1.f;
    RgX X;
    rg_xload<SAMPLE, 1>(X, io.wsb, row0, 128 * c, SAMPLE ? bc * 4 : 0, g, lane);
#pragma unroll 1
    for (int k = 0; k < NTL; ++k) {
        const int rowbase = row0 + 32 * k, bs0 = SAMPLE ? bc * 4 : 0;
        rg_xload<SAMPLE, 0>(X, io.wsb, rowbase, 128 * c + 32 * k, bs0, g, lane);
        bf16x8 af[4];
        rg_conv(X, g, lane, cw, cb, af);
        const bf16x8 g0 = X.g[0], g1 = X.g[1], g2 = X.g[2], g3 = X.g[3];
        __builtin_amdgcn_sched_barrier(0);
        f32x16 Z1, Z2;
        rgc_block<SAMPLE, 0>(io, gwl, af, g0, g1, g, bs0, lane, E0, E1, F0, F1, rc0, ch0, cp0, Z1, Z2);
        rgc_store<0>(io, stg, Z1, Z2, g, rowbase, lane);
        __builtin_amdgcn_sched_barrier(0);
        rgc_block<SAMPLE, 1>(io, gwl, af, g2, g3, g, bs0, lane, E0, E1, F0, F1, rc1, ch1, cp1, Z1, Z2);
        __builtin_amdgcn_sched_barrier(0);
        if (!SAMPLE) { if (k + 1 < NTL) rg_xload<SAMPLE, 1>(X, io.wsb, rowbase + 32, 128 * c + 32 * k + 32, 0, g, lane); }
        __builtin_amdgcn_sched_barrier(0);
        rgc_store<1>(io, stg, Z1, Z2, g, rowbase, lane);
    }
    if (!SAMPLE) {
        if (hi == 0) { const size_t o = ((size_t)bu * 16 + c) * LRU + g * 64 + cl;
            ((GAS float*)io.suma)[o] = cp0; ((GAS float*)io.sumh)[o] = ch0; ((GAS float*)io.suma)[o + 32] = cp1; ((GAS float*)io.sumh)[o + 32] = ch1; }
        if (c == 15) {
#pragma unroll
            for (int j = 0; j < 3; ++j) { const unsigned short xv = ((const GAS bf16*)io.proj)[(size_t)(bu * SEQ + SEQ - 3 + j) * NIN + 1536 + g * 64 + lane];
                ((GAS float*)io.out)[OFF_NCP + ((size_t)bu * 3 + j) * LRU + g * 64 + lane] = __uint_as_float((unsigned)xv << 16); }
        }
    } else {
#pragma unroll
        for (int sq = 0; sq < 4; ++sq) {
            const int bb = bc * 4 + sq;
#pragma unroll
            for (int j = 0; j < 3; ++j) { const unsigned short xv = ((const GAS bf16*)io.proj)[(size_t)(MP + bb * DECT + 5 + j) * NIN + 1536 + g * 64 + lane];
                ((GAS float*)io.out)[OFF_NCS + ((size_t)bb * 3 + j) * LRU + g * 64 + lane] = __uint_as_float((unsigned)xv << 16); }
        }
    }
}

struct RgRaw { v4u x[4]; v4u h; };
__device__ __forceinline__ void rgp_load(RgRaw& R, const unsigned char* wsb, int rowbase, int tt0, int g, int lane) {
    const GAS unsigned char* pb = (const GAS unsigned char*)wsb;
#pragma unroll
    for (int i = 0; i < 4; ++i) { const int r = 8 * i + (lane >> 3); const unsigned ch = (unsigned)((lane & 7) ^ ((r >> 1) & 7));
        R.x[i] = *(const GAS v4u*)(pb + ((unsigned)WS_PROJ + ((unsigned)(rowbase + r) * (unsigned)NIN + (unsigned)(1536 + g * 64) + 8u * ch) * 2u)); }
    { const int hr = (lane >> 3) < 3 ? (lane >> 3) : 2;
      const unsigned off = (tt0 - 3 + hr >= 0) ? (unsigned)WS_PROJ + ((unsigned)(rowbase - 3 + hr) * (unsigned)NIN + (unsigned)(1536 + g * 64 + 8 * (lane & 7))) * 2u
                                               : (unsigned)WS_XRS + ((unsigned)((DECB * 3 + hr) * LRU + g * 64 + 8 * (lane & 7))) * 2u;
      R.h = *(const GAS v4u*)(pb + off); }
}
__device__ __forceinline__ void rgp_load_gate(v4u (&G)[4], const unsigned char* wsb, int rowbase, int g, int lane) {
    const GAS unsigned char* pb = (const GAS unsigned char*)wsb;
#pragma unroll
    for (int i = 0; i < 4; ++i) { const int r = 8 * i + (lane >> 3); const unsigned ch = (unsigned)((lane & 7) ^ ((r >> 1) & 7));
        G[i] = *(const GAS v4u*)(pb + ((unsigned)WS_PROJ + ((unsigned)(rowbase + r) * (unsigned)NIN + (unsigned)(2048 + g * 64) + 8u * ch) * 2u)); }
}
__device__ __forceinline__ void rgp_task(const RgIo& io, const LAS float* cw, const LAS float* cb, const LAS unsigned char* gwl, LAS unsigned char* stg, LAS unsigned char* hal, int g, int bc, int lane_in) {
    int lane = lane_in; asm volatile("" : "+v"(lane));
    const bf16x8 E0 = make_E(0, lane), E1 = make_E(1, lane), F0 = make_F(0, lane), F1 = make_F(1, lane);
    const int c = bc & 15, bu = bc >> 4;
    const int hi = lane >> 5, cl = lane & 31;
    const RgConst rc0 = rg_load_consts(io, g, 0, lane), rc1 = rg_load_consts(io, g, 1, lane);
    const int row0 = bu * SEQ + 128 * c;
    float ch0 = 0.f, ch1 = 0.f, cp0 = 1.f, cp1 = 1.f;
    RgRaw R;
    rgp_load(R, io.wsb, row0, 128 * c, g, lane);
#pragma unroll 1
    for (int k = 0; k < 4; ++k) {
        const int rowbase = row0 + 32 * k;
        RgX X;
        v4u GR[4]; rgp_load_gate(GR, io.wsb, rowbase, g, lane);
#pragma unroll
        for (int i = 0; i < 4; ++i) *(LAS v4u*)(stg + i * 1024 + 16 * lane) = R.x[i];
        *(LAS v4u*)(hal + 16 * lane) = R.h;
#pragma unroll
        for (int j = 0; j < 4; ++j) { const int rr = cl - 3 + j; const LAS unsigned char* rp = rr >= 0 ? stg + rr * 128 : hal + (rr + 3) * 128; const int sw = rr >= 0 ? ((rr >> 1) & 7) : 0;
#pragma unroll
            for (int ks = 0; ks < 4; ++ks) X.x[ks][j] = *(const LAS v4u*)(rp + 16 * ((2 * ks + hi) ^ sw)); }
#pragma unroll
        for (int i = 0; i < 4; ++i) *(LAS v4u*)(stg + i * 1024 + 16 * lane) = GR[i];
        { const int sw = (cl >> 1) & 7;
#pragma unroll
          for (int ks = 0; ks < 4; ++ks) X.g[ks] = *(const LAS bf16x8*)(stg + cl * 128 + 16 * ((2 * ks + hi) ^ sw)); }
        bf16x8 af[4];
        rg_conv(X, g, lane, cw, cb, af);
        const bf16x8 g0 = X.g[0], g1 = X.g[1], g2 = X.g[2], g3 = X.g[3];
        __builtin_amdgcn_sched_barrier(0);
        { const int kn = k < 3 ? k + 1 : k; rgp_load(R, io.wsb, row0 + 32 * kn, 128 * c + 32 * kn, g, lane); }
        __builtin_amdgcn_sched_barrier(0);
        f32x16 Z1, Z2;
        rgc_block<false, 0>(io, gwl, af, g0, g1, g, 0, lane, E0, E1, F0, F1, rc0, ch0, cp0, Z1, Z2);
        rgc_store<0>(io, stg, Z1, Z2, g, rowbase, lane);
        __builtin_amdgcn_sched_barrier(0);
        rgc_block<false, 1>(io, gwl, af, g2, g3, g, 0, lane, E0, E1, F0, F1, rc1, ch1, cp1, Z1, Z2);
        __builtin_amdgcn_sched_barrier(0);
        rgc_store<1>(io, stg, Z1, Z2, g, rowbase, lane);
    }
    if (hi == 0) { const size_t o = ((size_t)bu * 16 + c) * LRU + g * 64 + cl;
        ((GAS float*)io.suma)[o] = cp0; ((GAS float*)io.sumh)[o] = ch0; ((GAS float*)io.suma)[o + 32] = cp1; ((GAS float*)io.sumh)[o + 32] = ch1; }
    if (c == 15) {
#pragma unroll
        for (int j = 0; j < 3; ++j) { const unsigned short xv = ((const GAS bf16*)io.proj)[(size_t)(bu * SEQ + SEQ - 3 + j) * NIN + 1536 + g * 64 + lane];
            ((GAS float*)io.out)[OFF_NCP + ((size_t)bu * 3 + j) * LRU + g * 64 + lane] = __uint_as_float((unsigned)xv << 16); }
    }
}

template <int NP> struct CmbIn { float ls[NP]; v4u o[NP]; v4u y1, y2; };
template <int NP>
__device__ __forceinline__ void combine_load(CmbIn<NP>& in, const bf16* ob, const float* lse, size_t pstride_rows, size_t row, const bf16* y2_row, const bf16* mixed_row, int lane) {
    const int h = lane >> 3;
#pragma unroll
    for (int p = 0; p < NP; ++p) { in.ls[p] = ((const GAS float*)lse)[(p * pstride_rows + row) * 8 + h]; in.o[p] = *(const GAS v4u*)((const GAS bf16*)ob + (p * pstride_rows + row) * ATT + 8 * lane); }
    in.y1 = *(const GAS v4u*)((const GAS bf16*)mixed_row + ATT + 8 * lane);
    in.y2 = *(const GAS v4u*)((const GAS bf16*)y2_row + 8 * lane);
}
template <int NP>
__device__ __forceinline__ void combine_finish(const CmbIn<NP>& in, const f32x4 g0, const f32x4 g1, const f32x4 r0, const f32x4 r1, const float (&hin8)[8], bf16* mixed_row, int lane) {
    float mx = NEGV;
#pragma unroll
    for (int p = 0; p < NP; ++p) mx = fmaxf(mx, in.ls[p]);
    float acc[8], wsum = 0.f;
#pragma unroll
    for (int i = 0; i < 8; ++i) acc[i] = 0.f;
#pragma unroll
    for (int p = 0; p < NP; ++p) { const float wgt = ex2(in.ls[p] - mx); wsum += wgt; const v4u o = in.o[p];
        acc[0] += wgt * bflo(o.x); acc[1] += wgt * bfhi(o.x); acc[2] += wgt * bflo(o.y); acc[3] += wgt * bfhi(o.y);
        acc[4] += wgt * bflo(o.z); acc[5] += wgt * bfhi(o.z); acc[6] += wgt * bflo(o.w); acc[7] += wgt * bfhi(o.w); }
    const v4u y1 = in.y1, y2 = in.y2;
    float rn[8];
    rn[0] = bflo(y1.x) + bflo(y2.x) * hin8[0]; rn[1] = bfhi(y1.x) + bfhi(y2.x) * hin8[1]; rn[2] = bflo(y1.y) + bflo(y2.y) * hin8[2]; rn[3] = bfhi(y1.y) + bfhi(y2.y) * hin8[3];
    rn[4] = bflo(y1.z) + bflo(y2.z) * hin8[4]; rn[5] = bfhi(y1.z) + bfhi(y2.z) * hin8[5]; rn[6] = bflo(y1.w) + bflo(y2.w) * hin8[6]; rn[7] = bfhi(y1.w) + bfhi(y2.w) * hin8[7];
    const float iw = 1.0f / wsum; float ss = 0.f, sr = 0.f;
#pragma unroll
    for (int i = 0; i < 8; ++i) { acc[i] *= iw; ss += acc[i] * acc[i]; sr += rn[i] * rn[i]; }
    const float rstd = 1.0f / sqrtf(wave_sum(ss) * (1.0f / ATT) + NORM_EPS);
    const float rstdr = 1.0f / sqrtf(wave_sum(sr) * (1.0f / LRU) + NORM_EPS);
    v4u w; w.x = cvtpk(acc[0] * rstd * g0[0], acc[1] * rstd * g0[1]); w.y = cvtpk(acc[2] * rstd * g0[2], acc[3] * rstd * g0[3]);
    w.z = cvtpk(acc[4] * rstd * g1[0], acc[5] * rstd * g1[1]); w.w = cvtpk(acc[6] * rstd * g1[2], acc[7] * rstd * g1[3]);
    *(GAS v4u*)((GAS bf16*)mixed_row + 8 * lane) = w;
    v4u z; z.x = cvtpk(rn[0] * rstdr * r0[0], rn[1] * rstdr * r0[1]); z.y = cvtpk(rn[2] * rstdr * r0[2], rn[3] * rstdr * r0[3]);
    z.z = cvtpk(rn[4] * rstdr * r1[0], rn[5] * rstdr * r1[1]); z.w = cvtpk(rn[6] * rstdr * r1[2], rn[7] * rstdr * r1[3]);
    *(GAS v4u*)((GAS bf16*)mixed_row + ATT + 8 * lane) = z;
}
template <int NP>
__device__ __forceinline__ void combine_row(const bf16* ob, const float* lse, size_t pstride_rows, size_t row, const float* attg, const float* rnng, const bf16* y2_row, const float (&hin8)[8], bf16* mixed_row, int lane) {
    CmbIn<NP> in; combine_load<NP>(in, ob, lse, pstride_rows, row, y2_row, mixed_row, lane);
    const f32x4 g0 = *(const GAS f32x4*)((const GAS float*)attg + 8 * lane), g1 = *(const GAS f32x4*)((const GAS float*)attg + 8 * lane + 4);
    const f32x4 r0 = *(const GAS f32x4*)((const GAS float*)rnng + 8 * lane), r1 = *(const GAS f32x4*)((const GAS float*)rnng + 8 * lane + 4);
    combine_finish<NP>(in, g0, g1, r0, r1, hin8, mixed_row, lane);
}
__device__ __forceinline__ void combine_run(const bf16* ob, const float* lse, const float* attg, const float* rnng, const bf16* y2, const float* suma, const float* sumh, bf16* mixed, float* out, int run, int lane) {
    const int row0 = run * 16, b = row0 >> 11, c = (row0 >> 7) & 15;
    float hin[8];
#pragma unroll
    for (int i = 0; i < 8; ++i) hin[i] = 0.f;
    const GAS float* pa = (const GAS float*)suma + (size_t)b * 16 * LRU + 8 * lane; const GAS float* ph = (const GAS float*)sumh + (size_t)b * 16 * LRU + 8 * lane;
#pragma unroll 1
    for (int c0 = 0; c0 < c; c0 += 8) {
        f32x4 a0[8], a1[8], h0[8], h1[8];
#pragma unroll
        for (int u = 0; u < 8; ++u) { const int cc = c0 + u < 16 ? c0 + u : 15;
            a0[u] = *(const GAS f32x4*)(pa + cc * LRU); a1[u] = *(const GAS f32x4*)(pa + cc * LRU + 4); h0[u] = *(const GAS f32x4*)(ph + cc * LRU); h1[u] = *(const GAS f32x4*)(ph + cc * LRU + 4); }
#pragma unroll
        for (int u = 0; u < 8; ++u) { if (c0 + u < c) {
#pragma unroll
            for (int i = 0; i < 4; ++i) { hin[i] = a0[u][i] * hin[i] + h0[u][i]; hin[4 + i] = a1[u][i] * hin[4 + i] + h1[u][i]; } } }
    }
    for (int r = 0; r < 16; ++r) { const size_t row = (size_t)row0 + r;
        combine_row<3>(ob, lse, (size_t)MT, row, attg, rnng, y2 + row * LRU, hin, mixed + row * DM, lane); }
    if ((row0 & (SEQ - 1)) == SEQ - 16) {
        const f32x4 a0 = *(const GAS f32x4*)(pa + 15 * LRU), a1 = *(const GAS f32x4*)(pa + 15 * LRU + 4), h0 = *(const GAS f32x4*)(ph + 15 * LRU), h1 = *(const GAS f32x4*)(ph + 15 * LRU + 4);
        f32x4 o0, o1;
#pragma unroll
        for (int i = 0; i < 4; ++i) { o0[i] = a0[i] * hin[i] + h0[i]; o1[i] = a1[i] * hin[4 + i] + h1[i]; }
        GAS float* po = (GAS float*)out + OFF_NHP + (size_t)b * LRU + 8 * lane; *(GAS f32x4*)po = o0; *(GAS f32x4*)(po + 4) = o1;
    }
}

template <int NR>
__device__ __forceinline__ void final_norm_rows(const bf16* xb, float* y, const float* g, int m0, int stride, int lane) {
    v4u v[NR][2];
#pragma unroll
    for (int r = 0; r < NR; ++r) { const int m = m0 + r * stride; const int mc = m < MP ? m : MP - 1; const GAS v4u* xr = (const GAS v4u*)(xb + (size_t)mc * DM) + lane;
        v[r][0] = xr[0]; v[r][1] = xr[64]; }
    const GAS f32x4* gr = (const GAS f32x4*)g + 2 * lane;
    const f32x4 g0 = gr[0], g1 = gr[1], g2 = gr[128], g3 = gr[129];
#pragma unroll
    for (int r = 0; r < NR; ++r) { const int m = m0 + r * stride;
        f32x4 a0 = {bflo(v[r][0].x), bfhi(v[r][0].x), bflo(v[r][0].y), bfhi(v[r][0].y)}, a1 = {bflo(v[r][0].z), bfhi(v[r][0].z), bflo(v[r][0].w), bfhi(v[r][0].w)};
        f32x4 a2 = {bflo(v[r][1].x), bfhi(v[r][1].x), bflo(v[r][1].y), bfhi(v[r][1].y)}, a3 = {bflo(v[r][1].z), bfhi(v[r][1].z), bflo(v[r][1].w), bfhi(v[r][1].w)};
        const f32x4 q = a0 * a0 + a1 * a1 + a2 * a2 + a3 * a3;
        const float rstd = 1.0f / sqrtf(wave_sum((q[0] + q[1]) + (q[2] + q[3])) * (1.f / DM) + NORM_EPS);
        if (m < MP) { GAS f32x4* yr = (GAS f32x4*)(y + (size_t)m * DM) + 2 * lane;
            __builtin_nontemporal_store(a0 * rstd * g0, yr); __builtin_nontemporal_store(a1 * rstd * g1, yr + 1); __builtin_nontemporal_store(a2 * rstd * g2, yr + 128); __builtin_nontemporal_store(a3 * rstd * g3, yr + 129); } }
}
__device__ __forceinline__ void final_norm_sample_row(const bf16* xb, float* y, const float* slab, const float* g, int rs, int lane) {
    GAS f32x4* yr = (GAS f32x4*)(y + (size_t)(MP + rs) * DM) + lane; const GAS f32x4* gr = (const GAS f32x4*)g + lane;
    const GAS v2u* xr = (const GAS v2u*)(xb + (size_t)(MP + rs) * DM) + lane;
    f32x4 v[4];
#pragma unroll
    for (int j = 0; j < 4; ++j) { const v2u w = xr[64 * j]; v[j] = (f32x4){bflo(w.x), bfhi(w.x), bflo(w.y), bfhi(w.y)}; }
#pragma unroll 4
    for (int s = 0; s < 16; ++s) { const GAS f32x4* sp = (const GAS f32x4*)(slab + ((size_t)s * MS + rs) * DM) + lane;
#pragma unroll
        for (int j = 0; j < 4; ++j) v[j] += sp[64 * j]; }
    float sm = 0.f;
#pragma unroll
    for (int j = 0; j < 4; ++j) sm += (v[j].x * v[j].x + v[j].y * v[j].y) + (v[j].z * v[j].z + v[j].w * v[j].w);
    const float rstd = 1.0f / sqrtf(wave_sum(sm) * (1.f / DM) + NORM_EPS);
#pragma unroll
    for (int j = 0; j < 4; ++j) yr[64 * j] = v[j] * rstd * gr[64 * j];
}

#ifndef REP_P0
#define REP_P0 1
#endif
#ifndef REP_BAR
#define REP_BAR 0
#endif
#ifndef REP_PA
#define REP_PA 1
#endif
#ifndef PA_DUMMY
#define PA_DUMMY 0
#endif
#ifndef REP_SA
#define REP_SA 1
#endif
#ifndef REP_RG
#define REP_RG 1
#endif
#ifndef REP_CMB
#define REP_CMB 1
#endif
#ifndef REP_P1
#define REP_P1 1
#endif
#ifndef REP_P4
#define REP_P4 1
#endif
#ifndef REP_P5
#define REP_P5 1
#endif

#ifdef SK_PA
#define DO_PA(x)
#else
#define DO_PA(x) x
#endif
#ifdef SK_RA
#define DO_RA(x)
#else
#define DO_RA(x) x
#endif
#ifdef SK_SA
#define DO_SA(x)
#else
#define DO_SA(x) x
#endif
#ifdef SK_RB
#define DO_RB(x)
#else
#define DO_RB(x) x
#endif
#ifdef SK_RBS
#define DO_RBS(x)
#else
#define DO_RBS(x) x
#endif
#ifdef SK_GEMM
#define DO_GEMM if (0)
#else
#define DO_GEMM
#endif

struct Args { const float* in[23]; float* out; unsigned char* ws; };
constexpr int NWAVES = 8;
__global__ void __launch_bounds__(NWAVES * 64, 2) hymba_fwd(Args args) {
    extern __shared__ __attribute__((aligned(16))) unsigned char lds_raw[];
    LAS unsigned char* lds = (LAS unsigned char*)lds_raw;
    volatile LAS unsigned* MISC = (volatile LAS unsigned*)(lds + MISC_OFF);
    const int tid = threadIdx.x, lane = tid & 63, wave = __builtin_amdgcn_readfirstlane(tid >> 6);
    const int G = gridDim.x; const int bx = blockIdx.x; const int vcu = (G % 8 == 0) ? (bx % 8) * (G / 8) + bx / 8 : bx;
    const int gw = vcu * NWAVES + wave, NGW = G * NWAVES;
    unsigned char* ws = args.ws;
    gu32* ctl = (gu32*)(ws + WS_CTL);
    const float* x_prompt = args.in[0]; const float* x_sample = args.in[1]; const float* cache_k = args.in[2]; const float* cache_v = args.in[3];
    const float* state_conv = args.in[4]; const float* state_h = args.in[5]; const float* norm1_g = args.in[6]; const float* w_in = args.in[7];
    const float* rel_bias = args.in[8]; const float* conv_w = args.in[9]; const float* conv_b = args.in[10]; const float* gate_a_w = args.in[11];
    const float* gate_a_b = args.in[12]; const float* gate_x_w = args.in[13]; const float* gate_x_b = args.in[14]; const float* lru_lambda = args.in[15];
    const float* att_out_g = args.in[16]; const float* rnn_out_g = args.in[17]; const float* w_out = args.in[18]; const float* norm2_g = args.in[19];
    const float* w_mlp_in = args.in[20]; const float* w_mlp_out = args.in[21]; const float* final_g = args.in[22];
    float* out = args.out;
    bf16* Win_t = (bf16*)(ws + WS_WIN); bf16* Wout_t = (bf16*)(ws + WS_WOUT); bf16* W1_t = (bf16*)(ws + WS_W1); bf16* W2_t = (bf16*)(ws + WS_W2); bf16* GW = (bf16*)(ws + WS_GW);
    float* SS1 = (float*)(ws + WS_SS1); float* SUMA = (float*)(ws + WS_SUMA); float* SUMH = (float*)(ws + WS_SUMH); bf16* Y2B = (bf16*)(ws + WS_Y2); float* SLAB = (float*)(ws + WS_SLAB);
    float* LSE = (float*)(ws + WS_LSE); float* LSES = (float*)(ws + WS_LSES); bf16* OBS = (bf16*)(ws + WS_OBS); bf16* OB = (bf16*)(ws + WS_OB);
    bf16* XN = (bf16*)(ws + WS_XN); bf16* PROJ = (bf16*)(ws + WS_PROJ); bf16* MIXED = (bf16*)(ws + WS_MIXED); bf16* X1B = (bf16*)(ws + WS_X1B); bf16* HB = (bf16*)(ws + WS_HB);

    for (int u = tid; u < (LDS_BYTES - LDSCTL_OFF) / 4; u += NWAVES * 64) ((LAS unsigned*)(lds + LDSCTL_OFF))[u] = 0u;
    __syncthreads();
    XcdBarrier bar = xcd_barrier_post((unsigned*)(ctl + CW_BAR), MISC + 8);

    for (int rep_ = 0; rep_ < REP_P0; ++rep_) {
        int lane0 = lane; asm volatile("" : "+v"(lane0));
        LAS float* scr = (LAS float*)(lds + RING_OFF + wave * 16384);
        constexpr int I_IN = (DM / 64) * (NIN / 32), I_O = (DM / 64) * (DM / 32), I_1 = (DM / 64) * (FF / 32), I_2 = (FF / 64) * (DM / 32);
        constexpr int NITEMS = I_IN + I_O + I_1 + I_2;
        for (int it = gw; it < NITEMS; it += NGW) {
            int r = it;
            if (r < I_IN) { p0_transpose_item(w_in, nullptr, DM, NIN, Win_t, scr, r, lane0); continue; } r -= I_IN;
            if (r < I_O) { p0_transpose_item(w_out, nullptr, DM, DM, Wout_t, scr, r, lane0); continue; } r -= I_O;
            if (r < I_1) { p0_transpose_item(w_mlp_in, norm2_g, DM, FF, W1_t, scr, r, lane0); continue; } r -= I_1;
            p0_transpose_item(w_mlp_out, nullptr, FF, DM, W2_t, scr, r, lane0);
        }
        for (int idx = gw * 64 + lane0; idx < 2 * 8 * 64 * 64; idx += NGW * 64) {
            const int mat = idx >> 15, g = (idx >> 12) & 7, o = (idx >> 6) & 63, i = idx & 63;
            const float v = (mat ? gate_x_w : gate_a_w)[g * 4096 + i * 64 + o];
            GW[idx] = (bf16)(cvtpk(v, v) & 0xffffu);
        }
        for (int idx = gw * 64 + lane0; idx < (DECB + 1) * 3 * LRU; idx += NGW * 64) { const float v = idx < DECB * 3 * LRU ? state_conv[idx] : 0.f; ((bf16*)(ws + WS_XRS))[idx] = (bf16)(cvtpk(v, v) & 0xffffu); }
        for (int m0 = gw; m0 < MT; m0 += 4 * NGW) rms_rows_to_bf16<4>(x_prompt, x_sample, norm1_g, XN, m0, NGW, lane0);
    }
    xcd_barrier(bar);

    {
        pg8::Gemm g{XN, Win_t, MT, NIN, DM}; pg8::StaticOrder S; S.init(MT, NIN, G, bx);
        pg8::EpiInProj E{PROJ, out, QSCALE};
        for (int rep_ = 0; rep_ < REP_P1; ++rep_) { DO_GEMM pg8::gemm_phase<pg8::EpiInProj, pg8::StaticOrder, true, true>(lds + RING_OFF, g, S, E); }
    }
    xcd_barrier(bar);

    {
        const int rgg = vcu & 7;
        build_tables(lds, rel_bias, conv_w, conv_b, GW, rgg, tid);
        __syncthreads();
        const LAS float* btab = (const LAS float*)(lds + BT_OFF); const LAS float* tabS = (const LAS float*)(lds + TS_OFF);
        const LAS float* cw = (const LAS float*)(lds + CW_OFF); const LAS float* cb = (const LAS float*)(lds + CB_OFF);
        const RgIo io{PROJ, ws, state_h, gate_a_b, gate_x_b, lru_lambda, GW, MIXED, Y2B, SUMA, SUMH, out};
        const int sagrp = gw % 3;
#define SA_PASS() do { for (int rep_ = 0; rep_ < REP_SA; ++rep_) for (int id = gw; id < 4096; id += NGW) sa_task(PROJ, cache_k, cache_v, OBS, LSES, tabS, lds + STG_OFF + wave * 4096, id, lane); } while (0)
#define PA_PASS(lo, hi) do { for (int rep_ = 0; rep_ < REP_PA; ++rep_) for (int id = gw + (lo) * NGW; id < 24576 && id < (hi); id += NGW) \
        pa_task(PROJ, rep_ ? (bf16*)HB : OB, rep_ ? (float*)(HB + (size_t)MT * 2048) : LSE, btab, lds + STG_OFF + wave * 4096, id, lane, rep_ ? PA_DUMMY : 0); } while (0)
        if (sagrp == 0) SA_PASS();
        PA_PASS(0, gw + 6 * NGW);
        if (sagrp == 1) SA_PASS();
        PA_PASS(6, 24576);
        { const LAS unsigned char* gwl = lds + GWL_OFF;
          for (int rep_ = 0; rep_ < REP_RG; ++rep_) { for (int bc = (vcu >> 3) * NWAVES + wave; bc < 256; bc += (G >> 3) * NWAVES) rgp_task(io, cw, cb, gwl, lds + STG_OFF + wave * 4096, lds + HAL_OFF + wave * 1024, rgg, bc, lane);
              if (wave == NWAVES - 1) for (int bc = vcu >> 3; bc < 32; bc += (G >> 3)) rgc_task<true>(io, cw, cb, gwl, lds + STG_OFF + wave * 4096, rgg, bc, lane); } }
        if (sagrp == 2) SA_PASS();
#undef SA_PASS
#undef PA_PASS
    }
    xcd_barrier(bar);

    for (int rep_ = 0; rep_ < REP_BAR; ++rep_) xcd_barrier(bar);
    for (int rep_ = 0; rep_ < REP_CMB; ++rep_) {
        int lane3 = lane; asm volatile("" : "+v"(lane3));
        for (int run = gw; run < MP / 16; run += NGW) combine_run(OB, LSE, att_out_g, rnn_out_g, Y2B, SUMA, SUMH, MIXED, out, run, lane3);
        const float hz[8] = {0.f, 0.f, 0.f, 0.f, 0.f, 0.f, 0.f, 0.f};
        for (int rs = gw; rs < MS; rs += NGW) combine_row<4>(OBS, LSES, (size_t)MS, (size_t)rs, att_out_g, rnn_out_g, Y2B + (size_t)(MP + rs) * LRU, hz, MIXED + (size_t)(MP + rs) * DM, lane3);
    }
    xcd_barrier(bar);

    {
        pg8::Gemm g{MIXED, Wout_t, MT, DM, DM}; pg8::StaticOrder S; S.init(MT, DM, G, bx);
        pg8::EpiWout E{x_prompt, x_sample, X1B, SS1};
        for (int rep_ = 0; rep_ < REP_P4; ++rep_) { DO_GEMM pg8::gemm_phase<pg8::EpiWout, pg8::StaticOrder, true, true>(lds + RING_OFF, g, S, E); }
    }
    xcd_barrier(bar);

    {
        pg8::Gemm g{X1B, W1_t, MT, FF, DM}; pg8::StaticOrder S; S.init(MT, FF, G, bx);
        pg8::EpiUp E{HB, SS1};
        for (int rep_ = 0; rep_ < REP_P5; ++rep_) { DO_GEMM pg8::gemm_phase<pg8::EpiUp, pg8::StaticOrder, true, true>(lds + RING_OFF, g, S, E); }
    }
    xcd_barrier(bar);

    {
        { pg8::Gemm g{HB, W2_t, MP, DM, FF}; pg8::StaticOrder S; S.init(MP, DM, G, bx);
          pg8::EpiDown E{X1B};
          DO_GEMM pg8::gemm_phase<pg8::EpiDown, pg8::StaticOrder, true, true>(lds + RING_OFF, g, S, E); }
        __syncthreads();
        { pg8::Gemm g2{(const bf16*)(args.ws + WS_HB), (const bf16*)(args.ws + WS_W2), MT, DM, 256, FF}; const pg8::SplitKOrder S2{(int)gridDim.x, (int)blockIdx.x, 16};
          pg8::EpiSlab E2{(float*)(args.ws + WS_SLAB)};
          DO_GEMM pg8::gemm_phase<pg8::EpiSlab, pg8::SplitKOrder, true, true>(lds + RING_OFF, g2, S2, E2); }
    }
    xcd_barrier(bar);

    int lane7 = lane; asm volatile("" : "+v"(lane7));
    for (int m0 = gw; m0 < MP; m0 += 4 * NGW) final_norm_rows<4>(X1B, out + OFF_Y, final_g, m0, NGW, lane7);
    for (int rs = NGW - 1 - gw; rs < MS; rs += NGW) final_norm_sample_row(X1B, out + OFF_Y, SLAB, final_g, rs, lane7);
}

extern "C" void kernel_launch(void* const* d_in, const int* in_sizes, int n_in, void* d_out, int out_size, void* d_ws, size_t ws_size, hipStream_t stream) {
    static int grid = 0;
    if (grid == 0) {
        if (n_in != 23 || in_sizes[0] != MP * DM || (size_t)out_size != OUT_TOTAL || ws_size < WS_END) {
            fprintf(stderr, "kernel_launch: shape mismatch: n_in %d in0 %d out %d ws %zu (need %zu); nothing launched\n", n_in, n_in > 0 ? in_sizes[0] : -1, out_size, ws_size, (size_t)WS_END); grid = -1; return; }
        int dev = 0, cus = 0, per_cu = 0;
        if (hipGetDevice(&dev) != hipSuccess || hipDeviceGetAttribute(&cus, hipDeviceAttributeMultiprocessorCount, dev) != hipSuccess) { fprintf(stderr, "kernel_launch: device query failed\n"); grid = -1; return; }
        if (hipFuncSetAttribute((const void*)hymba_fwd, hipFuncAttributeMaxDynamicSharedMemorySize, LDS_BYTES) != hipSuccess) { fprintf(stderr, "kernel_launch: hipFuncSetAttribute failed\n"); grid = -1; return; }
        if (hipOccupancyMaxActiveBlocksPerMultiprocessor(&per_cu, (const void*)hymba_fwd, NWAVES * 64, LDS_BYTES) != hipSuccess || per_cu < 1)
            fprintf(stderr, "kernel_launch: note: occupancy query reports %d workgroups per CU\n", per_cu);
        (void)hipGetLastError();
        grid = cus;
    }
    if (grid < 0) return;
    if (hipMemsetAsync((char*)d_ws + WS_CTL, 0, CTL_ZERO_BYTES, stream) != hipSuccess) { fprintf(stderr, "kernel_launch: memset failed\n"); return; }
    Args a{};
    for (int i = 0; i < 23; ++i) a.in[i] = (const float*)d_in[i];
    a.out = (float*)d_out; a.ws = (unsigned char*)d_ws;
    hipLaunchKernelGGL(hymba_fwd, dim3(grid), dim3(NWAVES * 64), LDS_BYTES, stream, a);
    const hipError_t le = hipPeekAtLastError();
    if (le != hipSuccess) fprintf(stderr, "kernel_launch: launch failed: %s\n", hipGetErrorName(le));
}
```

Before: 1.262 ms.

## Prefetch V tiles earlier in prompt attention and widen final norm loads

```diff
diff --git a/kernel.hip b/kernel.hip
--- a/kernel.hip
+++ b/kernel.hip
@@ -160,7 +160,7 @@
     __device__ __forceinline__ void done(const Unit&) const {}
 };
 
-template <class Epi, class Sched, bool ALIGN_EPI = false, bool SP2 = false>
+template <class Epi, class Sched, bool ALIGN_EPI = false, bool SP2 = false, int AUXA = 0>
 __device__ __forceinline__ void gemm_phase(PG8_LAS unsigned char* lds, const Gemm g, const Sched& S, const Epi& E) {
     int tid_ = threadIdx.x; asm volatile("" : "+v"(tid_));
     const int tid = tid_, wid = __builtin_amdgcn_readfirstlane(tid >> 6), lane = tid & 63, wr = wid >> 2, wc = wid & 3, fr = lane & 15, fq = lane >> 4;
@@ -178,6 +178,8 @@
 #define PG8_SB(b, h) ((4 + (b) * 2 + (h)) * HTB)
 #define PG8_STAGE(bufoff, gbase, voff) do { _Pragma("unroll") for (int _i = 0; _i < 2; ++_i) \
         __builtin_amdgcn_global_load_lds((const unsigned*)((const char*)(gbase) + (voff)[_i]), (PG8_LAS unsigned*)(lds + (bufoff) + ldsw + _i * 8192), 16, 0, 0); } while (0)
+#define PG8_STAGEA(bufoff, gbase, voff) do { _Pragma("unroll") for (int _i = 0; _i < 2; ++_i) \
+        __builtin_amdgcn_global_load_lds((const unsigned*)((const char*)(gbase) + (voff)[_i]), (PG8_LAS unsigned*)(lds + (bufoff) + ldsw + _i * 8192), 16, 0, AUXA); } while (0)
 #define PG8_LDA(dst, b, h) do { _Pragma("unroll") for (int m = 0; m < 4; ++m) _Pragma("unroll") for (int k = 0; k < 2; ++k) dst[m][k] = *(const PG8_LAS bf16x8*)(lds + PG8_SA(b, h) + aoff + m * 2048 + k * 1024); } while (0)
 #define PG8_LDB(dst, b, h) do { _Pragma("unroll") for (int n = 0; n < 2; ++n) _Pragma("unroll") for (int k = 0; k < 2; ++k) dst[n][k] = *(const PG8_LAS bf16x8*)(lds + PG8_SB(b, h) + boff + n * 2048 + k * 1024); } while (0)
 #define PG8_MMA(ai, bj, At, Bt) do { __builtin_amdgcn_s_setprio(1); _Pragma("unroll") for (int m = 0; m < 4; ++m) _Pragma("unroll") for (int n = 0; n < 2; ++n) _Pragma("unroll") for (int k = 0; k < 2; ++k) \
@@ -201,16 +203,16 @@
     const char* cA = (const char*)g.A + (size_t)cur.pm * tstep + (size_t)cur.ko * 2; const char* cB = (const char*)g.Bt + (size_t)cur.pn * tstep + (size_t)cur.ko * 2;
     S.a_ready(cur);
     if constexpr (SP2) {
-        PG8_STAGE(PG8_SB(0, 0), cB, voffB); PG8_STAGE(PG8_SB(0, 1), cB + hstep, voffB); PG8_STAGE(PG8_SA(0, 0), cA, voffA); PG8_STAGE(PG8_SA(0, 1), cA + hstep, voffA);
+        PG8_STAGE(PG8_SB(0, 0), cB, voffB); PG8_STAGE(PG8_SB(0, 1), cB + hstep, voffB); PG8_STAGEA(PG8_SA(0, 0), cA, voffA); PG8_STAGEA(PG8_SA(0, 1), cA + hstep, voffA);
         if (wr == 1) PG8_BAR;
         PG8_WAIT_V(2); PG8_BAR;
-        PG8_STAGE(PG8_SB(1, 0), cB + kstep, voffB); PG8_STAGE(PG8_SA(1, 0), cA + kstep, voffA); PG8_STAGE(PG8_SB(1, 1), cB + hstep + kstep, voffB);
+        PG8_STAGE(PG8_SB(1, 0), cB + kstep, voffB); PG8_STAGEA(PG8_SA(1, 0), cA + kstep, voffA); PG8_STAGE(PG8_SB(1, 1), cB + hstep + kstep, voffB);
         PG8_WAIT_V(6); PG8_BAR;
     } else {
-        PG8_STAGE(PG8_SB(0, 0), cB, voffB); PG8_STAGE(PG8_SA(0, 0), cA, voffA); PG8_STAGE(PG8_SB(0, 1), cB + hstep, voffB); PG8_STAGE(PG8_SA(0, 1), cA + hstep, voffA);
+        PG8_STAGE(PG8_SB(0, 0), cB, voffB); PG8_STAGEA(PG8_SA(0, 0), cA, voffA); PG8_STAGE(PG8_SB(0, 1), cB + hstep, voffB); PG8_STAGEA(PG8_SA(0, 1), cA + hstep, voffA);
         if (wr == 1) PG8_BAR;
         PG8_WAIT_V(4); PG8_BAR;
-        PG8_STAGE(PG8_SB(1, 0), cB + kstep, voffB); PG8_STAGE(PG8_SA(1, 0), cA + kstep, voffA); PG8_STAGE(PG8_SB(1, 1), cB + hstep + kstep, voffB);
+        PG8_STAGE(PG8_SB(1, 0), cB + kstep, voffB); PG8_STAGEA(PG8_SA(1, 0), cA + kstep, voffA); PG8_STAGE(PG8_SB(1, 1), cB + hstep + kstep, voffB);
         PG8_WAIT_V(6); PG8_BAR;
     }
     for (;;) {
@@ -223,28 +225,28 @@
             const char* a3 = a2 + kstep; const char* b3 = b2 + kstep;
             if (last && has_next) S.a_ready(nxt);
             if constexpr (SP2) {
-            PG8_LDB(B0, 0, 0); PG8_LDB(B1, 0, 1); PG8_SCHED; PG8_LDA(At, 0, 0); PG8_STAGE(PG8_SA(1, 1), a1 + hstep, voffA);
+            PG8_LDB(B0, 0, 0); PG8_LDB(B1, 0, 1); PG8_SCHED; PG8_LDA(At, 0, 0); PG8_STAGEA(PG8_SA(1, 1), a1 + hstep, voffA);
             PG8_WAIT_V(8); PG8_WAIT_L(0); PG8_BAR; PG8_MMA(0, 0, At, B0); PG8_MMA(0, 1, At, B1); PG8_BAR; PG8_SCHED;
-            PG8_LDA(At, 0, 1); PG8_STAGE(PG8_SB(0, 0), b2, voffB); PG8_STAGE(PG8_SB(0, 1), b2 + hstep, voffB); PG8_STAGE(PG8_SA(0, 0), a2, voffA);
+            PG8_LDA(At, 0, 1); PG8_STAGE(PG8_SB(0, 0), b2, voffB); PG8_STAGE(PG8_SB(0, 1), b2 + hstep, voffB); PG8_STAGEA(PG8_SA(0, 0), a2, voffA);
             PG8_WAIT_V(8); PG8_WAIT_L(0); PG8_BAR; PG8_MMA(1, 0, At, B0); PG8_MMA(1, 1, At, B1); PG8_BAR; PG8_SCHED;
-            PG8_LDB(B0, 1, 0); PG8_LDB(B1, 1, 1); PG8_SCHED; PG8_LDA(At, 1, 0); PG8_STAGE(PG8_SA(0, 1), a2 + hstep, voffA);
+            PG8_LDB(B0, 1, 0); PG8_LDB(B1, 1, 1); PG8_SCHED; PG8_LDA(At, 1, 0); PG8_STAGEA(PG8_SA(0, 1), a2 + hstep, voffA);
             PG8_WAIT_V(8); PG8_WAIT_L(0); PG8_BAR; PG8_MMA(0, 0, At, B0); PG8_MMA(0, 1, At, B1); PG8_BAR; PG8_SCHED;
-            PG8_LDA(At, 1, 1); PG8_STAGE(PG8_SB(1, 0), b3, voffB); PG8_STAGE(PG8_SB(1, 1), b3 + hstep, voffB); PG8_STAGE(PG8_SA(1, 0), a3, voffA);
+            PG8_LDA(At, 1, 1); PG8_STAGE(PG8_SB(1, 0), b3, voffB); PG8_STAGE(PG8_SB(1, 1), b3 + hstep, voffB); PG8_STAGEA(PG8_SA(1, 0), a3, voffA);
             PG8_WAIT_V(8); PG8_WAIT_L(0); PG8_BAR; PG8_MMA(1, 0, At, B0); PG8_MMA(1, 1, At, B1); PG8_BAR; PG8_SCHED;
             } else {
-            PG8_LDB(B0, 0, 0); PG8_SCHED; PG8_LDA(At, 0, 0); PG8_STAGE(PG8_SA(1, 1), a1 + hstep, voffA);
+            PG8_LDB(B0, 0, 0); PG8_SCHED; PG8_LDA(At, 0, 0); PG8_STAGEA(PG8_SA(1, 1), a1 + hstep, voffA);
             PG8_WAIT_L(8); PG8_BAR; PG8_WAIT_L(0); PG8_MMA(0, 0, At, B0); PG8_BAR; PG8_SCHED;
             PG8_LDB(B1, 0, 1); PG8_STAGE(PG8_SB(0, 0), b2, voffB);
             PG8_BAR; PG8_WAIT_L(0); PG8_MMA(0, 1, At, B1); PG8_BAR;
-            PG8_LDA(At, 0, 1); PG8_STAGE(PG8_SA(0, 0), a2, voffA);
+            PG8_LDA(At, 0, 1); PG8_STAGEA(PG8_SA(0, 0), a2, voffA);
             PG8_BAR; PG8_WAIT_L(0); PG8_MMA(1, 0, At, B0); PG8_BAR; PG8_SCHED;
             PG8_STAGE(PG8_SB(0, 1), b2 + hstep, voffB);
             PG8_WAIT_V(6); PG8_BAR; PG8_MMA(1, 1, At, B1); PG8_BAR;
-            PG8_LDB(B0, 1, 0); PG8_SCHED; PG8_LDA(At, 1, 0); PG8_STAGE(PG8_SA(0, 1), a2 + hstep, voffA);
+            PG8_LDB(B0, 1, 0); PG8_SCHED; PG8_LDA(At, 1, 0); PG8_STAGEA(PG8_SA(0, 1), a2 + hstep, voffA);
             PG8_WAIT_L(8); PG8_BAR; PG8_WAIT_L(0); PG8_MMA(0, 0, At, B0); PG8_BAR; PG8_SCHED;
             PG8_LDB(B1, 1, 1); PG8_STAGE(PG8_SB(1, 0), b3, voffB);
             PG8_BAR; PG8_WAIT_L(0); PG8_MMA(0, 1, At, B1); PG8_BAR;
-            PG8_LDA(At, 1, 1); PG8_STAGE(PG8_SA(1, 0), a3, voffA);
+            PG8_LDA(At, 1, 1); PG8_STAGEA(PG8_SA(1, 0), a3, voffA);
             PG8_BAR; PG8_WAIT_L(0); PG8_MMA(1, 0, At, B0); PG8_BAR; PG8_SCHED;
             PG8_STAGE(PG8_SB(1, 1), b3 + hstep, voffB);
             PG8_WAIT_V(6); PG8_BAR; PG8_MMA(1, 1, At, B1); PG8_BAR;
@@ -271,6 +273,7 @@
 #undef PG8_SA
 #undef PG8_SB
 #undef PG8_STAGE
+#undef PG8_STAGEA
 #undef PG8_LDA
 #undef PG8_LDB
 #undef PG8_MMA
@@ -371,6 +374,7 @@
     const v4i16_t lo = __builtin_amdgcn_ds_read_tr16_b64_v4i16((LAS v4i16_t*)p0), hh = __builtin_amdgcn_ds_read_tr16_b64_v4i16((LAS v4i16_t*)p1);
     return __builtin_shufflevector(lo, hh, 0, 1, 2, 3, 4, 5, 6, 7);
 }
+__device__ __forceinline__ int lane_id_now() { int l; asm volatile("v_mbcnt_lo_u32_b32 %0, -1, 0\n\tv_mbcnt_hi_u32_b32 %0, -1, %0" : "=v"(l)); return l; }
 #define XB_TMO      128
 #define XB_XCNT(j)  (256  + 64 * (j))
 #define XB_XSUB(j)  (1280 + 64 * (j))
@@ -500,6 +504,9 @@
         *(LAS v4u*)(lds + GWL_OFF + mat * 8192 + orow * 128 + 16 * (chn ^ ((orow >> 1) & 7))) = v; }
 }
 
+#ifndef PA_NVE
+#define PA_NVE 2
+#endif
 template <int NT>
 __device__ __forceinline__ void pa_body(const GAS bf16* proj, GAS bf16* po, GAS float* plse, const LAS float* tb0, LAS unsigned char* stg, int rowq, unsigned offk0, unsigned ostep, unsigned ostepq, int lane, const bf16x8 E0, const bf16x8 E1) {
     const int hi = lane >> 5, kv = lane & 31;
@@ -507,6 +514,7 @@
     { const GAS bf16* pq = proj + (size_t)rowq * NIN + hi * 8;
 #pragma unroll
       for (int ks = 0; ks < 4; ++ks) qf[ks] = *(const GAS bf16x8*)(pq + 16 * ks); }
+    constexpr int NVE = NT < PA_NVE ? NT : PA_NVE;
     v4u kr[NT][4];
 #pragma unroll
     for (int j = 0; j < NT; ++j)
@@ -522,19 +530,15 @@
     for (int j = 0; j < NT; ++j) {
 #pragma unroll
         for (int i = 0; i < 4; ++i) *(LAS v4u*)(wr + i * 1024) = kr[j][i];
+        if (j < NVE) {
+#pragma unroll
+            for (int i = 0; i < 4; ++i) { const int row = 8 * i + (lane >> 3); const unsigned ch = (unsigned)((lane & 7) ^ ((row >> 1) & 7));
+                kr[j][i] = *(const GAS v4u*)(proj + (offk0 + (unsigned)j * ostep + (unsigned)i * (ostep >> 2) + 1024u + 8u * ch)); } }
         f32x16 a = zero;
 #pragma unroll
         for (int ks = 0; ks < 4; ++ks) a = MFMA32(*(const LAS bf16x8*)(rd0 + 16 * ((2 * ks + hi) ^ sw)), qf[ks], a);
         p[j] = a;
     }
-    __builtin_amdgcn_sched_barrier(0);
-    constexpr int NV1 = NT < 2 ? NT : 2;
-    v4u vr[NT][4];
-#pragma unroll
-    for (int j = 0; j < NV1; ++j)
-#pragma unroll
-        for (int i = 0; i < 4; ++i) { const int row = 8 * i + (lane >> 3); const unsigned ch = (unsigned)((lane & 7) ^ ((row >> 1) & 7));
-            vr[j][i] = *(const GAS v4u*)(proj + (offk0 + (unsigned)j * ostep + (unsigned)i * (ostep >> 2) + 1024u + 8u * ch)); }
     float m = NEGV;
 #pragma unroll
     for (int j = 0; j < NT; ++j) { const LAS float* tb = tb0 - 32 * (j + 5 - NT);
@@ -552,15 +556,15 @@
     l = lo_half(l) + hi_half(l);
     __builtin_amdgcn_sched_barrier(0);
 #pragma unroll
-    for (int j = NV1; j < NT; ++j)
+    for (int j = NVE; j < NT; ++j)
 #pragma unroll
         for (int i = 0; i < 4; ++i) { const int row = 8 * i + (lane >> 3); const unsigned ch = (unsigned)((lane & 7) ^ ((row >> 1) & 7));
-            vr[j][i] = *(const GAS v4u*)(proj + (offk0 + (unsigned)j * ostep + (unsigned)i * (ostep >> 2) + 1024u + 8u * ch)); }
+            kr[j][i] = *(const GAS v4u*)(proj + (offk0 + (unsigned)j * ostep + (unsigned)i * (ostep >> 2) + 1024u + 8u * ch)); }
     f32x16 o0 = zero, o1 = zero;
 #pragma unroll
     for (int j = 0; j < NT; ++j) {
 #pragma unroll
-        for (int i = 0; i < 4; ++i) *(LAS v4u*)(wr + i * 1024) = vr[j][i];
+        for (int i = 0; i < 4; ++i) *(LAS v4u*)(wr + i * 1024) = kr[j][i];
         const bf16x8 v0 = *(const LAS bf16x8*)(rd0 + 16 * ((0 + hi) ^ sw)), v1 = *(const LAS bf16x8*)(rd0 + 16 * ((2 + hi) ^ sw)), v2 = *(const LAS bf16x8*)(rd0 + 16 * ((4 + hi) ^ sw)), v3 = *(const LAS bf16x8*)(rd0 + 16 * ((6 + hi) ^ sw));
         f32x16 x0 = MFMA32(v0, E0, zero); x0 = MFMA32(v1, E1, x0);
         f32x16 x1 = MFMA32(v2, E0, zero); x1 = MFMA32(v3, E1, x1);
@@ -983,20 +987,24 @@
 
 template <int NR>
 __device__ __forceinline__ void final_norm_rows(const bf16* xb, float* y, const float* g, int m0, int stride, int lane) {
-    v4u v[NR][2];
-#pragma unroll
-    for (int r = 0; r < NR; ++r) { const int m = m0 + r * stride; const int mc = m < MP ? m : MP - 1; const GAS v4u* xr = (const GAS v4u*)(xb + (size_t)mc * DM) + lane;
-        v[r][0] = xr[0]; v[r][1] = xr[64]; }
-    const GAS f32x4* gr = (const GAS f32x4*)g + 2 * lane;
-    const f32x4 g0 = gr[0], g1 = gr[1], g2 = gr[128], g3 = gr[129];
+    v2u v[NR][4];
+#pragma unroll
+    for (int r = 0; r < NR; ++r) { const int m = m0 + r * stride; const int mc = m < MP ? m : MP - 1; const GAS v2u* xr = (const GAS v2u*)(xb + (size_t)mc * DM) + lane;
+#pragma unroll
+        for (int j = 0; j < 4; ++j) v[r][j] = xr[64 * j]; }
+    const GAS f32x4* gr = (const GAS f32x4*)g + lane;
+    f32x4 gg[4];
+#pragma unroll
+    for (int j = 0; j < 4; ++j) gg[j] = gr[64 * j];
 #pragma unroll
     for (int r = 0; r < NR; ++r) { const int m = m0 + r * stride;
-        f32x4 a0 = {bflo(v[r][0].x), bfhi(v[r][0].x), bflo(v[r][0].y), bfhi(v[r][0].y)}, a1 = {bflo(v[r][0].z), bfhi(v[r][0].z), bflo(v[r][0].w), bfhi(v[r][0].w)};
-        f32x4 a2 = {bflo(v[r][1].x), bfhi(v[r][1].x), bflo(v[r][1].y), bfhi(v[r][1].y)}, a3 = {bflo(v[r][1].z), bfhi(v[r][1].z), bflo(v[r][1].w), bfhi(v[r][1].w)};
-        const f32x4 q = a0 * a0 + a1 * a1 + a2 * a2 + a3 * a3;
-        const float rstd = 1.0f / sqrtf(wave_sum((q[0] + q[1]) + (q[2] + q[3])) * (1.f / DM) + NORM_EPS);
-        if (m < MP) { GAS f32x4* yr = (GAS f32x4*)(y + (size_t)m * DM) + 2 * lane;
-            __builtin_nontemporal_store(a0 * rstd * g0, yr); __builtin_nontemporal_store(a1 * rstd * g1, yr + 1); __builtin_nontemporal_store(a2 * rstd * g2, yr + 128); __builtin_nontemporal_store(a3 * rstd * g3, yr + 129); } }
+        f32x4 a[4]; float s = 0.f;
+#pragma unroll
+        for (int j = 0; j < 4; ++j) { a[j] = (f32x4){bflo(v[r][j].x), bfhi(v[r][j].x), bflo(v[r][j].y), bfhi(v[r][j].y)}; s += (a[j].x * a[j].x + a[j].y * a[j].y) + (a[j].z * a[j].z + a[j].w * a[j].w); }
+        const float rstd = 1.0f / sqrtf(wave_sum(s) * (1.f / DM) + NORM_EPS);
+        if (m < MP) { GAS f32x4* yr = (GAS f32x4*)(y + (size_t)m * DM) + lane;
+#pragma unroll
+            for (int j = 0; j < 4; ++j) __builtin_nontemporal_store(a[j] * rstd * gg[j], yr + 64 * j); } }
 }
 __device__ __forceinline__ void final_norm_sample_row(const bf16* xb, float* y, const float* slab, const float* g, int rs, int lane) {
     GAS f32x4* yr = (GAS f32x4*)(y + (size_t)(MP + rs) * DM) + lane; const GAS f32x4* gr = (const GAS f32x4*)g + lane;
@@ -1025,6 +1033,9 @@
 #ifndef REP_PA
 #define REP_PA 1
 #endif
+#ifndef P6_AUXA
+#define P6_AUXA 0
+#endif
 #ifndef PA_DUMMY
 #define PA_DUMMY 0
 #endif
@@ -1033,6 +1044,9 @@
 #endif
 #ifndef REP_RG
 #define REP_RG 1
+#endif
+#ifndef REP_P7
+#define REP_P7 1
 #endif
 #ifndef REP_CMB
 #define REP_CMB 1
@@ -1106,7 +1120,7 @@
     XcdBarrier bar = xcd_barrier_post((unsigned*)(ctl + CW_BAR), MISC + 8);
 
     for (int rep_ = 0; rep_ < REP_P0; ++rep_) {
-        int lane0 = lane; asm volatile("" : "+v"(lane0));
+        const int lane0 = lane_id_now();
         LAS float* scr = (LAS float*)(lds + RING_OFF + wave * 16384);
         constexpr int I_IN = (DM / 64) * (NIN / 32), I_O = (DM / 64) * (DM / 32), I_1 = (DM / 64) * (FF / 32), I_2 = (FF / 64) * (DM / 32);
         constexpr int NITEMS = I_IN + I_O + I_1 + I_2;
@@ -1160,7 +1174,7 @@
 
     for (int rep_ = 0; rep_ < REP_BAR; ++rep_) xcd_barrier(bar);
     for (int rep_ = 0; rep_ < REP_CMB; ++rep_) {
-        int lane3 = lane; asm volatile("" : "+v"(lane3));
+        const int lane3 = lane_id_now();
         for (int run = gw; run < MP / 16; run += NGW) combine_run(OB, LSE, att_out_g, rnn_out_g, Y2B, SUMA, SUMH, MIXED, out, run, lane3);
         const float hz[8] = {0.f, 0.f, 0.f, 0.f, 0.f, 0.f, 0.f, 0.f};
         for (int rs = gw; rs < MS; rs += NGW) combine_row<4>(OBS, LSES, (size_t)MS, (size_t)rs, att_out_g, rnn_out_g, Y2B + (size_t)(MP + rs) * LRU, hz, MIXED + (size_t)(MP + rs) * DM, lane3);
@@ -1192,9 +1206,11 @@
     }
     xcd_barrier(bar);
 
-    int lane7 = lane; asm volatile("" : "+v"(lane7));
-    for (int m0 = gw; m0 < MP; m0 += 4 * NGW) final_norm_rows<4>(X1B, out + OFF_Y, final_g, m0, NGW, lane7);
+    for (int rep7_ = 0; rep7_ < REP_P7; ++rep7_) {
+    const int lane7 = lane_id_now();
+    for (int m0 = gw; m0 < MP; m0 += 8 * NGW) final_norm_rows<8>(X1B, out + OFF_Y, final_g, m0, NGW, lane7);
     for (int rs = NGW - 1 - gw; rs < MS; rs += NGW) final_norm_sample_row(X1B, out + OFF_Y, SLAB, final_g, rs, lane7);
+    }
 }
 
 extern "C" void kernel_launch(void* const* d_in, const int* in_sizes, int n_in, void* d_out, int out_size, void* d_ws, size_t ws_size, hipStream_t stream) {
```

Measured after the change: 1.235 ms. -2.1%, faster.
